# Kernel optimization log

Hardware: AMD Instinct MI355X
Metric: run time of the kernel (lower is better)

## Reference

```python
"""Hybrid streaming encoder trunk, one inference step (DEPTH layers), two request groups sharing weights.

Each layer (macaron, Hymba-style parallel head groups):
  x += 0.5 * SwiGLU_a(RMSNorm(x))
  h  = RMSNorm(x); z = h @ w_in  (one combined projection, columns = [q | k | v | u])
       head group A: sliding-window GQA (window 128 rounded to whole chunks, chunk-causal) with
                     per-head attention sinks, QK-norm and partial rotary on first quarter of head dims
       head group B: multi-scale causal pooling mixer on u (windows 2/4/8/16 per channel group),
                     (mean - u) -> per-group linear map -> per-channel scale
  x += concat(A, B) @ w_out
  x += 0.5 * SwiGLU_b(RMSNorm(x))
  x += sigmoid(RMSNorm(x) @ w_pe_gate) * (p[i] @ w_pe_up)

Inputs:
  x_prompt (BATCH, SEQ, D_MODEL), x_sample (DEC_BATCH, DEC_SEQ, D_MODEL)
  p_prompt (DEPTH, BATCH, SEQ, 256), p_sample (DEPTH, DEC_BATCH, DEC_SEQ, 256)
  cache_k, cache_v (DEPTH, DEC_BATCH, min(WINDOW, PAST_LEN), N_KV_HEADS, HEAD_DIM): post-norm/rotary keys, values
  state_pool (DEPTH, DEC_BATCH, POOL_HIST, POOL_WIDTH): last 15 pooling-mixer input rows
  per-layer weights stacked on a leading DEPTH axis.
Output tuple:
  (y_prompt (BATCH, SEQ, D_MODEL), y_sample (DEC_BATCH, DEC_SEQ, D_MODEL),
   new_k_prompt (DEPTH, BATCH, WINDOW, N_KV_HEADS, HEAD_DIM), new_v_prompt (same),
   new_pool_prompt (DEPTH, BATCH, POOL_HIST, POOL_WIDTH),
   new_k_sample (DEPTH, DEC_BATCH, WINDOW, N_KV_HEADS, HEAD_DIM), new_v_sample (same),
   new_pool_sample (DEPTH, DEC_BATCH, POOL_HIST, POOL_WIDTH))
"""
import jax, jax.numpy as jnp
from jax import lax

D_MODEL = 1024
BATCH = 32
SEQ = 2048
DEPTH = 2
DEC_BATCH = 32
DEC_SEQ = 64
PAST_LEN = 4096

CHUNK = 64
PE_DIM = 256
HEAD_DIM = 64
ATTN_WIDTH = D_MODEL // 2
N_HEADS = ATTN_WIDTH // HEAD_DIM
N_KV_HEADS = max(1, N_HEADS // 4)
GQA_GROUP = N_HEADS // N_KV_HEADS
POOL_WIDTH = D_MODEL - ATTN_WIDTH
POOL_WINDOWS = (2, 4, 8, 16)
N_POOL_GROUPS = len(POOL_WINDOWS)
POOL_GROUP = POOL_WIDTH // N_POOL_GROUPS
POOL_HIST = max(POOL_WINDOWS) - 1
MIX_WIDTH = ATTN_WIDTH + POOL_WIDTH
WINDOW = 128
WIN_CHUNKS = WINDOW // CHUNK
ROPE_DIM = HEAD_DIM // 4
ROPE_THETA = 500000.0
D_FF = ((8 * D_MODEL // 3 + 255) // 256) * 256
EPS = 1e-6
NEG = -1e30
Q_COLS = N_HEADS * HEAD_DIM
KV_COLS = N_KV_HEADS * HEAD_DIM
IN_COLS = Q_COLS + 2 * KV_COLS + POOL_WIDTH


def rmsnorm(x, g):
    xf = x.astype(jnp.float32)
    y = xf * lax.rsqrt(jnp.mean(xf * xf, axis=-1, keepdims=True) + EPS)
    return (y * g.astype(jnp.float32)).astype(x.dtype)


def swiglu(h, w_in, w_out):
    gate, up = jnp.split(h @ w_in, 2, axis=-1)
    return (jax.nn.silu(gate) * up) @ w_out


def rope_partial(x, pos):
    half = ROPE_DIM // 2
    inv = jnp.power(jnp.float32(ROPE_THETA), -jnp.arange(half, dtype=jnp.float32) / half)
    ang = pos.astype(jnp.float32)[:, None] * inv[None, :]
    cos = jnp.cos(ang)[:, None, :]
    sin = jnp.sin(ang)[:, None, :]
    xf = x.astype(jnp.float32)
    x1, x2, rest = xf[..., :half], xf[..., half:ROPE_DIM], xf[..., ROPE_DIM:]
    out = jnp.concatenate([x1 * cos - x2 * sin, x2 * cos + x1 * sin, rest], axis=-1)
    return out.astype(x.dtype)


def mixer_inputs(h, w_in, q_norm, k_norm, pos):
    B, T, _ = h.shape
    z = h @ w_in
    q, k, v, u = jnp.split(z, [Q_COLS, Q_COLS + KV_COLS, Q_COLS + 2 * KV_COLS], axis=-1)
    q = rope_partial(rmsnorm(q.reshape(B, T, N_HEADS, HEAD_DIM), q_norm), pos)
    k = rope_partial(rmsnorm(k.reshape(B, T, N_KV_HEADS, HEAD_DIM), k_norm), pos)
    v = v.reshape(B, T, N_KV_HEADS, HEAD_DIM)
    return q, k, v, u


def attend(q, k, v, valid, sinks):
    B, N, Lq = q.shape[:3]
    qg = q.reshape(B, N, Lq, N_KV_HEADS, GQA_GROUP, HEAD_DIM)
    s = jnp.einsum('bnqhgd,bnshd->bnhgqs', qg, k).astype(jnp.float32) * (HEAD_DIM ** -0.5)
    s = jnp.where(valid[None, :, None, None, None, :], s, NEG)
    sink = jnp.broadcast_to(sinks.astype(jnp.float32).reshape(1, 1, N_KV_HEADS, GQA_GROUP, 1, 1),
                            s.shape[:-1] + (1,))
    pr = jax.nn.softmax(jnp.concatenate([s, sink], axis=-1), axis=-1)[..., :-1]
    o = jnp.einsum('bnhgqs,bnshd->bnqhgd', pr.astype(v.dtype), v)
    return o.reshape(B, N, Lq, ATTN_WIDTH)


def window_attn_prompt(q, k, v, sinks):
    B, T = q.shape[:2]
    NC = T // CHUNK
    pad = WIN_CHUNKS * CHUNK

    def band(x):
        xp = jnp.pad(x, ((0, 0), (pad, 0), (0, 0), (0, 0)))
        xc = xp.reshape(B, NC + WIN_CHUNKS, CHUNK, N_KV_HEADS, HEAD_DIM)
        return jnp.concatenate([xc[:, j:j + NC] for j in range(WIN_CHUNKS + 1)], axis=2)

    kb, vb = band(k), band(v)
    key_pos = (jnp.arange(NC)[:, None] * CHUNK - pad
               + jnp.arange((WIN_CHUNKS + 1) * CHUNK)[None, :])
    o = attend(q.reshape(B, NC, CHUNK, N_HEADS, HEAD_DIM), kb, vb, key_pos >= 0, sinks)
    return o.reshape(B, T, ATTN_WIDTH)


def window_attn_cached(q, k_all, v_all, sinks):
    B, T = q.shape[:2]
    Lk = k_all.shape[1]
    o = attend(q[:, None], k_all[:, None], v_all[:, None], jnp.ones((1, Lk), dtype=bool), sinks)
    return o.reshape(B, T, ATTN_WIDTH)


def pool_mix(u_ext, pos, w_pool, pool_scale):
    B = u_ext.shape[0]
    T = pos.shape[0]
    uf = u_ext.astype(jnp.float32)
    cs = jnp.concatenate([jnp.zeros_like(uf[:, :1]), lax.cumsum(uf, axis=1)], axis=1)
    end = cs[:, POOL_HIST + 1:]
    means = []
    for gi, w in enumerate(POOL_WINDOWS):
        sl = slice(gi * POOL_GROUP, (gi + 1) * POOL_GROUP)
        start = cs[:, POOL_HIST + 1 - w:POOL_HIST + 1 - w + T, sl]
        cnt = jnp.minimum(pos + 1, w).astype(jnp.float32)[:, None]
        means.append((end[..., sl] - start) / cnt)
    d = (jnp.concatenate(means, axis=-1) - uf[:, POOL_HIST:]).astype(u_ext.dtype)
    d = d.reshape(B, T, N_POOL_GROUPS, POOL_GROUP)
    y = jnp.einsum('btgc,gcd->btgd', d, w_pool).reshape(B, T, POOL_WIDTH)
    return y * pool_scale


def run_layer(x, pe, pos, k_hist, v_hist, u_hist, wts, i):
    x = x + 0.5 * swiglu(rmsnorm(x, wts['norm_ffa'][i]), wts['w_ffa_in'][i], wts['w_ffa_out'][i])
    h = rmsnorm(x, wts['norm_mix'][i])
    q, k, v, u = mixer_inputs(h, wts['w_in'][i], wts['q_norm'][i], wts['k_norm'][i], pos)
    if k_hist is None:
        a = window_attn_prompt(q, k, v, wts['sinks'][i])
        k_all, v_all = k, v
        u_ext = jnp.pad(u, ((0, 0), (POOL_HIST, 0), (0, 0)))
    else:
        k_all = jnp.concatenate([k_hist, k], axis=1)
        v_all = jnp.concatenate([v_hist, v], axis=1)
        a = window_attn_cached(q, k_all, v_all, wts['sinks'][i])
        u_ext = jnp.concatenate([u_hist, u], axis=1)
    m = pool_mix(u_ext, pos, wts['w_pool'][i], wts['pool_scale'][i])
    x = x + jnp.concatenate([a, m], axis=-1) @ wts['w_out'][i]
    x = x + 0.5 * swiglu(rmsnorm(x, wts['norm_ffb'][i]), wts['w_ffb_in'][i], wts['w_ffb_out'][i])
    gate = jax.nn.sigmoid(rmsnorm(x, wts['norm_pe'][i]) @ wts['w_pe_gate'][i])
    x = x + gate * (pe @ wts['w_pe_up'][i])
    return x, k_all[:, -WINDOW:], v_all[:, -WINDOW:], u_ext[:, -POOL_HIST:]


def setup_inputs(seed: int = 0) -> dict:
    key = jax.random.key(seed)
    ks = iter(jax.random.split(key, 32))

    def nrm(shape, scale):
        return jax.random.normal(next(ks), shape, jnp.float32) * scale

    win_rows = min(WINDOW, PAST_LEN)
    return {
        "x_prompt": nrm((BATCH, SEQ, D_MODEL), 1.0),
        "x_sample": nrm((DEC_BATCH, DEC_SEQ, D_MODEL), 1.0),
        "p_prompt": nrm((DEPTH, BATCH, SEQ, PE_DIM), 1.0),
        "p_sample": nrm((DEPTH, DEC_BATCH, DEC_SEQ, PE_DIM), 1.0),
        "cache_k": nrm((DEPTH, DEC_BATCH, win_rows, N_KV_HEADS, HEAD_DIM), 1.0),
        "cache_v": nrm((DEPTH, DEC_BATCH, win_rows, N_KV_HEADS, HEAD_DIM), 1.0),
        "state_pool": nrm((DEPTH, DEC_BATCH, POOL_HIST, POOL_WIDTH), 1.0),
        "norm_ffa": 1.0 + nrm((DEPTH, D_MODEL), 0.05),
        "w_ffa_in": nrm((DEPTH, D_MODEL, 2 * D_FF), D_MODEL ** -0.5),
        "w_ffa_out": nrm((DEPTH, D_FF, D_MODEL), D_FF ** -0.5),
        "norm_mix": 1.0 + nrm((DEPTH, D_MODEL), 0.05),
        "w_in": nrm((DEPTH, D_MODEL, IN_COLS), D_MODEL ** -0.5),
        "q_norm": 1.0 + nrm((DEPTH, HEAD_DIM), 0.05),
        "k_norm": 1.0 + nrm((DEPTH, HEAD_DIM), 0.05),
        "sinks": nrm((DEPTH, N_HEADS), 1.0),
        "w_pool": nrm((DEPTH, N_POOL_GROUPS, POOL_GROUP, POOL_GROUP), POOL_GROUP ** -0.5),
        "pool_scale": 1.0 + nrm((DEPTH, POOL_WIDTH), 0.05),
        "w_out": nrm((DEPTH, MIX_WIDTH, D_MODEL), MIX_WIDTH ** -0.5),
        "norm_ffb": 1.0 + nrm((DEPTH, D_MODEL), 0.05),
        "w_ffb_in": nrm((DEPTH, D_MODEL, 2 * D_FF), D_MODEL ** -0.5),
        "w_ffb_out": nrm((DEPTH, D_FF, D_MODEL), D_FF ** -0.5),
        "norm_pe": 1.0 + nrm((DEPTH, D_MODEL), 0.05),
        "w_pe_gate": nrm((DEPTH, D_MODEL, D_MODEL), D_MODEL ** -0.5),
        "w_pe_up": nrm((DEPTH, PE_DIM, D_MODEL), PE_DIM ** -0.5),
    }


def reference(x_prompt, x_sample, p_prompt, p_sample, cache_k, cache_v, state_pool,
              norm_ffa, w_ffa_in, w_ffa_out, norm_mix, w_in, q_norm, k_norm, sinks,
              w_pool, pool_scale, w_out, norm_ffb, w_ffb_in, w_ffb_out,
              norm_pe, w_pe_gate, w_pe_up):
    wts = dict(norm_ffa=norm_ffa, w_ffa_in=w_ffa_in, w_ffa_out=w_ffa_out,
               norm_mix=norm_mix, w_in=w_in, q_norm=q_norm, k_norm=k_norm, sinks=sinks,
               w_pool=w_pool, pool_scale=pool_scale, w_out=w_out,
               norm_ffb=norm_ffb, w_ffb_in=w_ffb_in, w_ffb_out=w_ffb_out,
               norm_pe=norm_pe, w_pe_gate=w_pe_gate, w_pe_up=w_pe_up)
    pos_p = jnp.arange(x_prompt.shape[1], dtype=jnp.int32)
    pos_s = PAST_LEN + jnp.arange(x_sample.shape[1], dtype=jnp.int32)
    xp, xs = x_prompt, x_sample
    kp, vp, up, ksm, vsm, usm = [], [], [], [], [], []
    for i in range(DEPTH):
        xp, k1, v1, u1 = run_layer(xp, p_prompt[i], pos_p, None, None, None, wts, i)
        xs, k2, v2, u2 = run_layer(xs, p_sample[i], pos_s, cache_k[i], cache_v[i], state_pool[i], wts, i)
        kp.append(k1); vp.append(v1); up.append(u1)
        ksm.append(k2); vsm.append(v2); usm.append(u2)
    return (xp, xs, jnp.stack(kp), jnp.stack(vp), jnp.stack(up),
            jnp.stack(ksm), jnp.stack(vsm), jnp.stack(usm))
```

## Files before the change

kernel.hip:

```cpp
#include <hip/hip_runtime.h>
#include <hip/hip_cooperative_groups.h>
#include <cstdio>
#include <cstdint>
namespace cg = cooperative_groups;
__device__ __forceinline__ int tid_of(int wv) { return wv * 64 + (int)__builtin_amdgcn_mbcnt_hi(~0u, __builtin_amdgcn_mbcnt_lo(~0u, 0u)); }
namespace pg8 {
#define PG8_LAS __attribute__((address_space(3)))
typedef unsigned short bf16_t;
typedef short bf16x8 __attribute__((ext_vector_type(8)));
typedef float f32x4 __attribute__((ext_vector_type(4)));
typedef unsigned u32x4 __attribute__((ext_vector_type(4)));
constexpr int BM = 256, BK = 64, HALF = 128, HTB = HALF * BK * 2  , STAGE_BYTES = 8 * HTB, NXCD = 8, WGM = 8;

__host__ __device__ __forceinline__ int lds_byte(int r, int c) { const int st = (r >> 4) * 2 + (c >> 5), rr = r & 15, cc = c & 31, ob = rr * 64 + cc * 2; return st * 1024 + (ob ^ (((ob >> 9) & 1) << 5)); }
__host__ __device__ __forceinline__ void stage_rc(int b, int& R, int& C) { const int st = b / 1024, sb = b % 1024, swz = sb ^ (((sb >> 9) & 1) << 5); R = (st >> 1) * 16 + swz / 64; C = (st & 1) * 32 + (swz % 64) / 2; }
__host__ __device__ __forceinline__ int perm32(int rho) { const int n = rho >> 4, i = rho & 15; return 8 * (i >> 2) + 4 * n + (i & 3); }

struct Unit { int pm, pn; };
struct Gemm { const bf16_t* A; const bf16_t* Bt; int M, N, K; };

struct StaticOrder {
    int nM, nN, nwg, G, c;
    __host__ __device__ void init(int M, int N, int G_, int c_) { nM = M / BM; nN = N / BM; nwg = nM * nN; G = G_; c = c_; }
    __host__ __device__ bool next(int i, Unit& u) const {
        const int L = i * G + c; if (L >= nwg) return false;
        int wgid = L; { const int q = nwg / NXCD, r = nwg % NXCD, xcd = wgid % NXCD, off = wgid / NXCD; wgid = (xcd < r ? xcd * (q + 1) : r * (q + 1) + (xcd - r) * q) + off; }
        const int nig = WGM * nN, gid = wgid / nig, fm = gid * WGM, gsz = (nM - fm) < WGM ? (nM - fm) : WGM;
        u.pm = fm + ((wgid % nig) % gsz); u.pn = (wgid % nig) / gsz; return true;
    }
    __device__ __forceinline__ void a_ready(const Unit&) const {}
    __device__ __forceinline__ void done(const Unit&) const {}
};
__device__ __forceinline__ unsigned cvt_pk_bf16(float lo, float hi) { unsigned r; asm volatile("v_cvt_pk_bf16_f32 %0, %1, %2" : "=v"(r) : "v"(lo), "v"(hi)); return r; }
typedef float f32x2 __attribute__((ext_vector_type(2)));
template <class Epi, class Sched, bool ALIGN_EPI = false, bool SP2 = false>
__device__ __forceinline__ void gemm_phase(PG8_LAS unsigned char* lds, const Gemm g, const Sched& S, const Epi& E, int wv) {
    int tid_ = tid_of(wv); asm volatile("" : "+v"(tid_));
    const int tid = tid_, wid = __builtin_amdgcn_readfirstlane(tid >> 6), lane = tid & 63, wr = wid >> 2, wc = wid & 3, fr = lane & 15, fq = lane >> 4;
    const int K = g.K, nt = K / BK;
    unsigned voffA[2], voffB[2];
#pragma unroll
    for (int i = 0; i < 2; ++i) { int R, C; stage_rc(tid * 16 + i * 8192, R, C); const int Rb = Epi::PERM ? ((R & ~31) + perm32(R & 31)) : R;
        voffA[i] = (unsigned)(R * K + C) * 2u; voffB[i] = (unsigned)(Rb * K + C) * 2u; }
    const size_t kstep = (size_t)(BK * 2);
    const size_t hstep = (size_t)HALF * K * 2;
    const size_t tstep = 2 * hstep;
    const unsigned ldsw = (unsigned)wid * 1024u;
    const int aoff = lds_byte(wr * 64 + fr, fq * 8), boff = lds_byte(wc * 32 + fr, fq * 8);
#define PG8_SA(b, h) (((b) * 2 + (h)) * HTB)
#define PG8_SB(b, h) ((4 + (b) * 2 + (h)) * HTB)
#define PG8_STAGE(bufoff, gbase, voff) do { _Pragma("unroll") for (int _i = 0; _i < 2; ++_i) \
        __builtin_amdgcn_global_load_lds((const unsigned*)((const char*)(gbase) + (voff)[_i]), (PG8_LAS unsigned*)(lds + (bufoff) + ldsw + _i * 8192), 16, 0, 0); } while (0)
#define PG8_LDA(dst, b, h) do { _Pragma("unroll") for (int m = 0; m < 4; ++m) _Pragma("unroll") for (int k = 0; k < 2; ++k) dst[m][k] = *(const PG8_LAS bf16x8*)(lds + PG8_SA(b, h) + aoff + m * 2048 + k * 1024); } while (0)
#define PG8_LDB(dst, b, h) do { _Pragma("unroll") for (int n = 0; n < 2; ++n) _Pragma("unroll") for (int k = 0; k < 2; ++k) dst[n][k] = *(const PG8_LAS bf16x8*)(lds + PG8_SB(b, h) + boff + n * 2048 + k * 1024); } while (0)
#define PG8_MMA(ai, bj, At, Bt) do { __builtin_amdgcn_s_setprio(1); _Pragma("unroll") for (int m = 0; m < 4; ++m) _Pragma("unroll") for (int n = 0; n < 2; ++n) _Pragma("unroll") for (int k = 0; k < 2; ++k) \
        acc[ai][bj][m][n] = __builtin_amdgcn_mfma_f32_16x16x32_bf16(Bt[n][k], At[m][k], acc[ai][bj][m][n], 0, 0, 0); __builtin_amdgcn_s_setprio(0); } while (0)
#define PG8_WAIT_V(n) asm volatile("s_waitcnt vmcnt(" #n ")" ::: "memory")
#define PG8_WAIT_L(n) asm volatile("s_waitcnt lgkmcnt(" #n ")" ::: "memory")
#define PG8_BAR __builtin_amdgcn_s_barrier()
#define PG8_SCHED __builtin_amdgcn_sched_barrier(0)
    Unit cur, nxt; int ui = 0;
    if (!S.next(0, cur)) return;
    f32x4 acc[2][2][4][2];
#pragma unroll
    for (int a = 0; a < 2; ++a)
#pragma unroll
        for (int b = 0; b < 2; ++b)
#pragma unroll
            for (int m = 0; m < 4; ++m)
#pragma unroll
                for (int n = 0; n < 2; ++n) acc[a][b][m][n] = (f32x4){0.f, 0.f, 0.f, 0.f};
    bf16x8 At[4][2], B0[2][2], B1[2][2];
    const char* cA = (const char*)g.A + (size_t)cur.pm * tstep; const char* cB = (const char*)g.Bt + (size_t)cur.pn * tstep;
    S.a_ready(cur);
    if constexpr (SP2) {
        PG8_STAGE(PG8_SB(0, 0), cB, voffB); PG8_STAGE(PG8_SB(0, 1), cB + hstep, voffB); PG8_STAGE(PG8_SA(0, 0), cA, voffA); PG8_STAGE(PG8_SA(0, 1), cA + hstep, voffA);
        if (wr == 1) PG8_BAR;
        PG8_WAIT_V(2); PG8_BAR;
        PG8_STAGE(PG8_SB(1, 0), cB + kstep, voffB); PG8_STAGE(PG8_SA(1, 0), cA + kstep, voffA); PG8_STAGE(PG8_SB(1, 1), cB + hstep + kstep, voffB);
        PG8_WAIT_V(6); PG8_BAR;
    } else {
        PG8_STAGE(PG8_SB(0, 0), cB, voffB); PG8_STAGE(PG8_SA(0, 0), cA, voffA); PG8_STAGE(PG8_SB(0, 1), cB + hstep, voffB); PG8_STAGE(PG8_SA(0, 1), cA + hstep, voffA);
        if (wr == 1) PG8_BAR;
        PG8_WAIT_V(4); PG8_BAR;
        PG8_STAGE(PG8_SB(1, 0), cB + kstep, voffB); PG8_STAGE(PG8_SA(1, 0), cA + kstep, voffA); PG8_STAGE(PG8_SB(1, 1), cB + hstep + kstep, voffB);
        PG8_WAIT_V(6); PG8_BAR;
    }
    for (;;) {
        const bool has_next = S.next(ui + 1, nxt);
        const char* nA = has_next ? (const char*)g.A + (size_t)nxt.pm * tstep : cA; const char* nB = has_next ? (const char*)g.Bt + (size_t)nxt.pn * tstep : cB;
        for (int t = 0; t < nt; t += 2) {
            const bool last = (t == nt - 2);
            const char* a1 = cA + (size_t)(t + 1) * kstep;
            const char* a2 = last ? nA : cA + (size_t)(t + 2) * kstep; const char* b2 = last ? nB : cB + (size_t)(t + 2) * kstep;
            const char* a3 = a2 + kstep; const char* b3 = b2 + kstep;
            if (last && has_next) S.a_ready(nxt);
            if constexpr (SP2) {
            PG8_LDB(B0, 0, 0); PG8_LDB(B1, 0, 1); PG8_SCHED; PG8_LDA(At, 0, 0); PG8_STAGE(PG8_SA(1, 1), a1 + hstep, voffA);
            PG8_WAIT_V(8); PG8_WAIT_L(0); PG8_BAR; PG8_MMA(0, 0, At, B0); PG8_MMA(0, 1, At, B1); PG8_BAR; PG8_SCHED;
            PG8_LDA(At, 0, 1); PG8_STAGE(PG8_SB(0, 0), b2, voffB); PG8_STAGE(PG8_SB(0, 1), b2 + hstep, voffB); PG8_STAGE(PG8_SA(0, 0), a2, voffA);
            PG8_WAIT_V(8); PG8_WAIT_L(0); PG8_BAR; PG8_MMA(1, 0, At, B0); PG8_MMA(1, 1, At, B1); PG8_BAR; PG8_SCHED;
            PG8_LDB(B0, 1, 0); PG8_LDB(B1, 1, 1); PG8_SCHED; PG8_LDA(At, 1, 0); PG8_STAGE(PG8_SA(0, 1), a2 + hstep, voffA);
            PG8_WAIT_V(8); PG8_WAIT_L(0); PG8_BAR; PG8_MMA(0, 0, At, B0); PG8_MMA(0, 1, At, B1); PG8_BAR; PG8_SCHED;
            PG8_LDA(At, 1, 1); PG8_STAGE(PG8_SB(1, 0), b3, voffB); PG8_STAGE(PG8_SB(1, 1), b3 + hstep, voffB); PG8_STAGE(PG8_SA(1, 0), a3, voffA);
            PG8_WAIT_V(8); PG8_WAIT_L(0); PG8_BAR; PG8_MMA(1, 0, At, B0); PG8_MMA(1, 1, At, B1); PG8_BAR; PG8_SCHED;
            } else {
            PG8_LDB(B0, 0, 0); PG8_SCHED; PG8_LDA(At, 0, 0); PG8_STAGE(PG8_SA(1, 1), a1 + hstep, voffA);
            PG8_WAIT_L(8); PG8_BAR; PG8_WAIT_L(0); PG8_MMA(0, 0, At, B0); PG8_BAR; PG8_SCHED;
            PG8_LDB(B1, 0, 1); PG8_STAGE(PG8_SB(0, 0), b2, voffB);
            PG8_BAR; PG8_WAIT_L(0); PG8_MMA(0, 1, At, B1); PG8_BAR;
            PG8_LDA(At, 0, 1); PG8_STAGE(PG8_SA(0, 0), a2, voffA);
            PG8_BAR; PG8_WAIT_L(0); PG8_MMA(1, 0, At, B0); PG8_BAR; PG8_SCHED;
            PG8_STAGE(PG8_SB(0, 1), b2 + hstep, voffB);
            PG8_WAIT_V(6); PG8_BAR; PG8_MMA(1, 1, At, B1); PG8_BAR;
            PG8_LDB(B0, 1, 0); PG8_SCHED; PG8_LDA(At, 1, 0); PG8_STAGE(PG8_SA(0, 1), a2 + hstep, voffA);
            PG8_WAIT_L(8); PG8_BAR; PG8_WAIT_L(0); PG8_MMA(0, 0, At, B0); PG8_BAR; PG8_SCHED;
            PG8_LDB(B1, 1, 1); PG8_STAGE(PG8_SB(1, 0), b3, voffB);
            PG8_BAR; PG8_WAIT_L(0); PG8_MMA(0, 1, At, B1); PG8_BAR;
            PG8_LDA(At, 1, 1); PG8_STAGE(PG8_SA(1, 0), a3, voffA);
            PG8_BAR; PG8_WAIT_L(0); PG8_MMA(1, 0, At, B0); PG8_BAR; PG8_SCHED;
            PG8_STAGE(PG8_SB(1, 1), b3 + hstep, voffB);
            PG8_WAIT_V(6); PG8_BAR; PG8_MMA(1, 1, At, B1); PG8_BAR;
            }
        }
        if constexpr (ALIGN_EPI) { if (wr == 0) PG8_BAR; }
        if constexpr (!Epi::AFTER_DRAIN) { E(acc, cur, wr, wc, fr, fq); S.done(cur); }
        if (!has_next) break;
#pragma unroll
        for (int a = 0; a < 2; ++a)
#pragma unroll
            for (int b = 0; b < 2; ++b)
#pragma unroll
                for (int m = 0; m < 4; ++m)
#pragma unroll
                    for (int n = 0; n < 2; ++n) acc[a][b][m][n] = (f32x4){0.f, 0.f, 0.f, 0.f};
        cur = nxt; cA = nA; cB = nB; ++ui;
        if constexpr (ALIGN_EPI) { if (wr == 1) PG8_BAR; }
    }
    PG8_WAIT_V(0);
    if constexpr (!ALIGN_EPI) { if (wr == 0) PG8_BAR; }
    PG8_BAR;
    if constexpr (Epi::AFTER_DRAIN) { E.fused(acc, cur, wr, wc, fr, fq, lds, wid, lane); S.done(cur); }
#undef PG8_SA
#undef PG8_SB
#undef PG8_STAGE
#undef PG8_LDA
#undef PG8_LDB
#undef PG8_MMA
#undef PG8_WAIT_V
#undef PG8_WAIT_L
#undef PG8_BAR
#undef PG8_SCHED
}
}

#define LAS __attribute__((address_space(3)))
using pg8::f32x4; using pg8::u32x4; using pg8::bf16_t; using pg8::bf16x8; using pg8::Unit;
typedef float f32x2 __attribute__((ext_vector_type(2)));
typedef __bf16 bf16x2_t __attribute__((ext_vector_type(2)));
typedef unsigned u32x2 __attribute__((ext_vector_type(2)));
constexpr int DM = 1024, DFF = 2816, NFF2 = 5632, NIN = 1280, PED = 256;
constexpr int MP = 65536, MS = 2048, MT = MP + MS;
constexpr int NB = 32, SEQ = 2048, DSEQ = 64, NLAYER = 2;
constexpr float EPS = 1e-6f, LOG2E = 1.4426950408889634f;
constexpr size_t MiB = 1u << 20;
constexpr size_t WL_FFA_IN = 0, WL_FFA_OUT = 11 * MiB, WL_IN = WL_FFA_OUT + 5 * MiB + MiB / 2, WL_OUT = WL_IN + 2 * MiB + MiB / 2, WL_FFB_IN = WL_OUT + 2 * MiB,
                 WL_FFB_OUT = WL_FFB_IN + 11 * MiB, WL_PEG = WL_FFB_OUT + 5 * MiB + MiB / 2, WL_PEU = WL_PEG + 2 * MiB, WL_POOL = WL_PEU + MiB / 2, WL_STRIDE = 41 * MiB;
static_assert(WL_POOL + 131072 <= WL_STRIDE, "weights map");
constexpr size_t WS_W = 0, WS_XB = 82 * MiB, WS_ACT = 214 * MiB, WS_Z = WS_ACT, WS_MIX = WS_ACT + 165 * MiB, WS_U = WS_ACT, WS_PB = 577 * MiB, WS_SSQ = 643 * MiB, WS_ROPE = 646 * MiB, WS_BAR = 646 * MiB + 512 * 1024, WS_XB2 = 647 * MiB, WS_U2 = 779 * MiB, WS_END = 911 * MiB;
static_assert((size_t)MT * DM * 2 == 132 * MiB && (size_t)MT * DFF * 2 == 363 * MiB && (size_t)MT * NIN * 2 == 165 * MiB && (size_t)2 * MT * PED * 2 == 66 * MiB, "buffer sizes");
constexpr size_t O_Y = 0, O_KP = (size_t)MT * DM, O_VP = O_KP + 1048576, O_UP = O_VP + 1048576, O_KS = O_UP + 491520, O_VS = O_KS + 1048576, O_US = O_VS + 1048576, O_END = O_US + 491520;

struct Params {
    const float* in[24]; float* out; unsigned char* ws;
};
enum { I_XP = 0, I_XS, I_PP, I_PS, I_CK, I_CV, I_SP, I_NFFA, I_WFFA_IN, I_WFFA_OUT, I_NMIX, I_WIN, I_QN, I_KN, I_SINK, I_WPOOL, I_PSCALE, I_WOUT, I_NFFB, I_WFFB_IN, I_WFFB_OUT, I_NPE, I_WPEG, I_WPEU };

__device__ __forceinline__ unsigned pk2(float lo, float hi) { f32x2 v = {lo, hi}; bf16x2_t b = __builtin_convertvector(v, bf16x2_t); return __builtin_bit_cast(unsigned, b); }
__device__ __forceinline__ float bflo(unsigned w) { return __uint_as_float(w << 16); }
__device__ __forceinline__ float bfhi(unsigned w) { return __uint_as_float(w & 0xffff0000u); }
__device__ __forceinline__ float rstd_of(const float* ssq, int row) { return __builtin_amdgcn_rsqf(ssq[row] * (1.0f / 1024.0f) + EPS); }
__device__ __forceinline__ float silu_f(float g) { return g * __builtin_amdgcn_rcpf(1.0f + __builtin_amdgcn_exp2f(-LOG2E * g)); }
__device__ __forceinline__ float sigm_f(float g) { return __builtin_amdgcn_rcpf(1.0f + __builtin_amdgcn_exp2f(-LOG2E * g)); }
__device__ __forceinline__ float wave_sum(float v) {
#pragma unroll
    for (int o = 1; o < 64; o <<= 1) v += __shfl_xor(v, o);
    return v;
}

struct EpiSwiglu {
    static constexpr bool PERM = true, AFTER_DRAIN = false;
    bf16_t* act; const float* ssq;
    __device__ __forceinline__ void operator()(const f32x4 (&acc)[2][2][4][2], const Unit& u, int wr, int wc, int fr, int fq) const {
        const int row0 = u.pm * 256 + wr * 64 + fr, col0 = u.pn * 128 + wc * 32 + 8 * fq;
#pragma unroll
        for (int ai = 0; ai < 2; ++ai)
#pragma unroll
            for (int m = 0; m < 4; ++m) {
                const int row = row0 + ai * 128 + m * 16; const float rs = rstd_of(ssq, row);
                const f32x4 g0 = acc[ai][0][m][0] * rs, g1 = acc[ai][0][m][1] * rs, u0 = acc[ai][1][m][0] * rs, u1 = acc[ai][1][m][1] * rs;
                u32x4 w;
                w.x = pk2(silu_f(g0[0]) * u0[0], silu_f(g0[1]) * u0[1]); w.y = pk2(silu_f(g0[2]) * u0[2], silu_f(g0[3]) * u0[3]);
                w.z = pk2(silu_f(g1[0]) * u1[0], silu_f(g1[1]) * u1[1]); w.w = pk2(silu_f(g1[2]) * u1[2], silu_f(g1[3]) * u1[3]);
                *(u32x4*)(act + (size_t)row * DFF + col0) = w;
            }
    }
};
struct EpiStore {
    static constexpr bool PERM = true, AFTER_DRAIN = false;
    bf16_t* O; int ldc; const float* ssq;
    __device__ __forceinline__ void operator()(const f32x4 (&acc)[2][2][4][2], const Unit& u, int wr, int wc, int fr, int fq) const {
        const int row0 = u.pm * 256 + wr * 64 + fr, col0 = u.pn * 256 + wc * 32 + 8 * fq;
#pragma unroll
        for (int ai = 0; ai < 2; ++ai)
#pragma unroll
            for (int m = 0; m < 4; ++m) {
                const int row = row0 + ai * 128 + m * 16; const float rs = ssq ? rstd_of(ssq, row) : 1.0f;
#pragma unroll
                for (int bj = 0; bj < 2; ++bj) {
                    const f32x4 v0 = acc[ai][bj][m][0] * rs, v1 = acc[ai][bj][m][1] * rs;
                    u32x4 w; w.x = pk2(v0[0], v0[1]); w.y = pk2(v0[2], v0[3]); w.z = pk2(v1[0], v1[1]); w.w = pk2(v1[2], v1[3]);
                    *(u32x4*)(O + (size_t)row * ldc + col0 + bj * 128) = w;
                }
            }
    }
};
template <int MODE> struct EpiResid {
    static constexpr bool PERM = true, AFTER_DRAIN = false;
    const bf16_t* xi; bf16_t* xo; float* yout; float* ssq_next; float scale; const bf16_t* U; const float* ssq_cur;
    __device__ __forceinline__ void operator()(const f32x4 (&acc)[2][2][4][2], const Unit& u, int wr, int wc, int fr, int fq) const {
        const int row0 = u.pm * 256 + wr * 64 + fr, col0 = u.pn * 256 + wc * 32 + 8 * fq;
#pragma unroll
        for (int ai = 0; ai < 2; ++ai)
#pragma unroll
            for (int m = 0; m < 4; ++m) {
                const int row = row0 + ai * 128 + m * 16; const size_t off = (size_t)row * DM + col0;
                const float rs = (MODE == 1) ? rstd_of(ssq_cur, row) : 0.f; float ss = 0.f;
#pragma unroll
                for (int bj = 0; bj < 2; ++bj) {
                    const u32x4 xw = *(const u32x4*)(xi + off + bj * 128);
                    f32x4 a0 = acc[ai][bj][m][0], a1 = acc[ai][bj][m][1];
                    if (MODE == 1) {
                        const u32x4 uu = *(const u32x4*)(U + off + bj * 128);
                        a0[0] = sigm_f(a0[0] * rs) * bflo(uu.x); a0[1] = sigm_f(a0[1] * rs) * bfhi(uu.x); a0[2] = sigm_f(a0[2] * rs) * bflo(uu.y); a0[3] = sigm_f(a0[3] * rs) * bfhi(uu.y);
                        a1[0] = sigm_f(a1[0] * rs) * bflo(uu.z); a1[1] = sigm_f(a1[1] * rs) * bfhi(uu.z); a1[2] = sigm_f(a1[2] * rs) * bflo(uu.w); a1[3] = sigm_f(a1[3] * rs) * bfhi(uu.w);
                    } else { a0 = a0 * scale; a1 = a1 * scale; }
                    const f32x4 v0 = (f32x4){bflo(xw.x), bfhi(xw.x), bflo(xw.y), bfhi(xw.y)} + a0, v1 = (f32x4){bflo(xw.z), bfhi(xw.z), bflo(xw.w), bfhi(xw.w)} + a1;
                    if (yout) { *(f32x4*)(yout + off + bj * 128) = v0; *(f32x4*)(yout + off + bj * 128 + 4) = v1; }
                    else {
                        u32x4 w; w.x = pk2(v0[0], v0[1]); w.y = pk2(v0[2], v0[3]); w.z = pk2(v1[0], v1[1]); w.w = pk2(v1[2], v1[3]);
                        *(u32x4*)(xo + off + bj * 128) = w;
                        ss += (v0[0] * v0[0] + v0[1] * v0[1]) + (v0[2] * v0[2] + v0[3] * v0[3]) + (v1[0] * v1[0] + v1[1] * v1[1]) + (v1[2] * v1[2] + v1[3] * v1[3]);
                    }
                }
                if (!yout) { ss += __shfl_xor(ss, 16); ss += __shfl_xor(ss, 32);
                    if (fq == 0) __hip_atomic_fetch_add(ssq_next + row, ss, __ATOMIC_RELAXED, __HIP_MEMORY_SCOPE_AGENT); }
                if (m & 1) asm volatile("" ::: "memory");
            }
    }
};

__device__ __forceinline__ void transpose_item(const float* W, int K, int N, bf16_t* WT, const float* gk, int mode, LAS float* scr_, int item, int lane) {
    LAS unsigned* scr = (LAS unsigned*)scr_;
    const int nblk = N / 64, kb = item / nblk, nb = item % nblk, k0 = 64 * kb, n0 = 64 * nb;
    const int sc = (mode == 1) ? (((n0 >> 7) & 1) * DFF + (n0 >> 8) * 128 + (n0 & 127)) : n0;
    const float* src = W + (size_t)k0 * N + sc + lane;
    float va[32], vb[32];
#pragma unroll
    for (int kp = 0; kp < 32; ++kp) { va[kp] = src[(size_t)(2 * kp) * N]; vb[kp] = src[(size_t)(2 * kp + 1) * N]; }
#pragma unroll
    for (int kp = 0; kp < 32; ++kp) {
        float a = va[kp], b = vb[kp];
        if (gk) { a *= gk[k0 + 2 * kp]; b *= gk[k0 + 2 * kp + 1]; }
        scr[kp * 65 + lane] = pk2(a, b);
    }
    asm volatile("s_waitcnt lgkmcnt(0)" ::: "memory");
    const int c = lane & 7;
#pragma unroll
    for (int j = 0; j < 8; ++j) { const int r = (lane >> 3) + 8 * j; const LAS unsigned* q = scr + (4 * c) * 65 + r;
        u32x4 o; o.x = q[0]; o.y = q[65]; o.z = q[130]; o.w = q[195];
        *(u32x4*)(WT + (size_t)(n0 + r) * K + k0 + 8 * c) = o; }
    asm volatile("s_waitcnt lgkmcnt(0)" ::: "memory");
}
__device__ __forceinline__ float rope_inv(int i) {
    return i == 0 ? 1.0f : i == 1 ? 0.1939227432012558f : i == 2 ? 0.03760603070259094f : i == 3 ? 0.007292664609849453f : i == 4 ? 0.0014142135623842478f : i == 5 ? 0.00027424818836152554f : i == 6 ? 5.3182957344688475e-05f : 1.0313385246263351e-05f;
}
__device__ __forceinline__ void sincos_d(float angf, float& c, float& s) {
    const double a = (double)angf; const double n = __builtin_rint(a * 0.63661977236758134308);
    const double r = __builtin_fma(-n, 1.5707963267948966192, a) - n * 6.123233995736766e-17; const double r2 = r * r;
    double sp = -7.6471637318198164759e-13; sp = sp * r2 + 1.6059043836821614599e-10; sp = sp * r2 - 2.5052108385441718775e-8; sp = sp * r2 + 2.7557319223985890653e-6; sp = sp * r2 - 1.9841269841269841270e-4; sp = sp * r2 + 8.3333333333333333333e-3; sp = sp * r2 - 1.6666666666666666667e-1;
    const double sn = r + r * r2 * sp;
    double cp = 4.7794773323873852974e-14; cp = cp * r2 - 1.1470745597729724714e-11; cp = cp * r2 + 2.0876756987868098979e-9; cp = cp * r2 - 2.7557319223985890653e-7; cp = cp * r2 + 2.4801587301587301587e-5; cp = cp * r2 - 1.3888888888888888889e-3; cp = cp * r2 + 4.1666666666666666667e-2; cp = cp * r2 - 0.5;
    const double cs = 1.0 + r2 * cp;
    const int q = ((int)n) & 3;
    const double cc = (q == 0) ? cs : (q == 1) ? -sn : (q == 2) ? -cs : sn;
    const double ss = (q == 0) ? sn : (q == 1) ? cs : (q == 2) ? -sn : -cs;
    c = (float)cc; s = (float)ss;
}
__device__ __forceinline__ void prologue(const Params& p, LAS unsigned char* L, int wv) {
    const int tid = tid_of(wv), lane = tid & 63, wave = __builtin_amdgcn_readfirstlane(tid >> 6);
    const int G = gridDim.x, gw = blockIdx.x * 8 + wave, NGW = G * 8; const int gt = blockIdx.x * 512 + tid, NGT = G * 512;
    LAS float* scr = (LAS float*)(L + wave * 16384);
    unsigned char* ws = p.ws;
    constexpr int I_FI = 16 * 88, I_FO = 44 * 16, I_IN = 16 * 20, I_O = 16 * 16, I_PG = 16 * 16, I_PU = 4 * 16;
    constexpr int PER_LAYER = 2 * I_FI + 2 * I_FO + I_IN + I_O + I_PG + I_PU;
    for (int it = gw; it < NLAYER * PER_LAYER; it += NGW) {
        const int l = it / PER_LAYER; int r = it % PER_LAYER; unsigned char* wl = ws + WS_W + (size_t)l * WL_STRIDE;
        if (r < I_FI) { transpose_item(p.in[I_WFFA_IN] + (size_t)l * DM * NFF2, DM, NFF2, (bf16_t*)(wl + WL_FFA_IN), p.in[I_NFFA] + l * DM, 1, scr, r, lane); continue; } r -= I_FI;
        if (r < I_FI) { transpose_item(p.in[I_WFFB_IN] + (size_t)l * DM * NFF2, DM, NFF2, (bf16_t*)(wl + WL_FFB_IN), p.in[I_NFFB] + l * DM, 1, scr, r, lane); continue; } r -= I_FI;
        if (r < I_FO) { transpose_item(p.in[I_WFFA_OUT] + (size_t)l * DFF * DM, DFF, DM, (bf16_t*)(wl + WL_FFA_OUT), nullptr, 0, scr, r, lane); continue; } r -= I_FO;
        if (r < I_FO) { transpose_item(p.in[I_WFFB_OUT] + (size_t)l * DFF * DM, DFF, DM, (bf16_t*)(wl + WL_FFB_OUT), nullptr, 0, scr, r, lane); continue; } r -= I_FO;
        if (r < I_IN) { transpose_item(p.in[I_WIN] + (size_t)l * DM * NIN, DM, NIN, (bf16_t*)(wl + WL_IN), p.in[I_NMIX] + l * DM, 0, scr, r, lane); continue; } r -= I_IN;
        if (r < I_O) { transpose_item(p.in[I_WOUT] + (size_t)l * DM * DM, DM, DM, (bf16_t*)(wl + WL_OUT), nullptr, 0, scr, r, lane); continue; } r -= I_O;
        if (r < I_PG) { transpose_item(p.in[I_WPEG] + (size_t)l * DM * DM, DM, DM, (bf16_t*)(wl + WL_PEG), p.in[I_NPE] + l * DM, 0, scr, r, lane); continue; } r -= I_PG;
        transpose_item(p.in[I_WPEU] + (size_t)l * PED * DM, PED, DM, (bf16_t*)(wl + WL_PEU), nullptr, 0, scr, r, lane);
    }
    for (int t = gt; t < NLAYER * 4 * 128 * 16; t += NGT) {
        const int ko = t & 15, n = (t >> 4) & 127, g = (t >> 11) & 3, l = t >> 13;
        const float* src = p.in[I_WPOOL] + ((size_t)(l * 4 + g) * 128 + 8 * ko) * 128 + n; const float sc = p.in[I_PSCALE][l * 512 + g * 128 + n];
        u32x4 o; o.x = pk2(src[0] * sc, src[128] * sc); o.y = pk2(src[256] * sc, src[384] * sc); o.z = pk2(src[512] * sc, src[640] * sc); o.w = pk2(src[768] * sc, src[896] * sc);
        *(u32x4*)((bf16_t*)(ws + WS_W + (size_t)l * WL_STRIDE + WL_POOL) + ((size_t)g * 128 + n) * 128 + 8 * ko) = o;
    }
    bf16_t* xb = (bf16_t*)(ws + WS_XB); float* ssq = (float*)(ws + WS_SSQ);
    for (int m0 = 4 * gw; m0 < MT; m0 += 4 * NGW) {
        const float* xr = (m0 < MP) ? p.in[I_XP] + (size_t)m0 * DM : p.in[I_XS] + (size_t)(m0 - MP) * DM;
        f32x4 v[4][4];
#pragma unroll
        for (int r = 0; r < 4; ++r)
#pragma unroll
            for (int j = 0; j < 4; ++j) v[r][j] = *((const f32x4*)(xr + (size_t)r * DM) + lane + 64 * j);
#pragma unroll
        for (int r = 0; r < 4; ++r) {
            float sq = 0.f;
#pragma unroll
            for (int j = 0; j < 4; ++j) sq += (v[r][j][0] * v[r][j][0] + v[r][j][1] * v[r][j][1]) + (v[r][j][2] * v[r][j][2] + v[r][j][3] * v[r][j][3]);
            sq = wave_sum(sq);
#pragma unroll
            for (int j = 0; j < 4; ++j) { u32x2 o; o.x = pk2(v[r][j][0], v[r][j][1]); o.y = pk2(v[r][j][2], v[r][j][3]); *((u32x2*)(xb + (size_t)(m0 + r) * DM) + lane + 64 * j) = o; }
            if (lane == 0) ssq[m0 + r] = sq;
        }
    }
    for (int t = gt; t < 8 * MT / 4; t += NGT) *((f32x4*)(ssq + MT) + t) = (f32x4){0.f, 0.f, 0.f, 0.f};
    bf16_t* pb = (bf16_t*)(ws + WS_PB);
    for (int t0 = gt; t0 < NLAYER * MT * 32; t0 += 4 * NGT) {
        f32x4 a[4], b[4]; size_t dsto[4];
#pragma unroll
        for (int u = 0; u < 4; ++u) {
            const int t = min(t0 + u * NGT, NLAYER * MT * 32 - 1);
            const int o8 = t & 31, m = (t >> 5) % MT, l = (t >> 5) / MT;
            const float* src = ((m < MP) ? p.in[I_PP] + ((size_t)l * MP + m) * PED : p.in[I_PS] + ((size_t)l * MS + (m - MP)) * PED) + 8 * o8;
            a[u] = *(const f32x4*)src; b[u] = *(const f32x4*)(src + 4); dsto[u] = ((size_t)l * MT + m) * PED + 8 * o8;
        }
#pragma unroll
        for (int u = 0; u < 4; ++u) { u32x4 o; o.x = pk2(a[u][0], a[u][1]); o.y = pk2(a[u][2], a[u][3]); o.z = pk2(b[u][0], b[u][1]); o.w = pk2(b[u][2], b[u][3]); *(u32x4*)(pb + dsto[u]) = o; }
    }
    float* rope = (float*)(ws + WS_ROPE);
    for (int t = gt; t < 2112 * 8; t += NGT) {
        const int i = t & 7, idx = t >> 3, pos = idx < 2048 ? idx : 4096 + idx - 2048;
        const float ang = (float)pos * rope_inv(i); float c, s; sincos_d(ang, c, s);
        rope[idx * 16 + i] = c; rope[idx * 16 + 8 + i] = s;
    }
}

constexpr int KROW = 72, DROW = 520;
constexpr int LK_OFF = 0, LV_OFF = 2 * 192 * KROW * 2, LMIX_END = 2 * LV_OFF;
static_assert(LMIX_END <= 131072 && 64 * DROW * 2 <= 131072, "mixer LDS");
typedef short v4i16_t __attribute__((ext_vector_type(4)));
__device__ __forceinline__ u32x2 tr_read(const LAS unsigned char* q) { const v4i16_t r = __builtin_amdgcn_ds_read_tr16_b64_v4i16((LAS v4i16_t*)q); return __builtin_bit_cast(u32x2, r); }
__device__ __forceinline__ bf16x8 pack8(const float* v) { u32x4 w; w.x = pk2(v[0], v[1]); w.y = pk2(v[2], v[3]); w.z = pk2(v[4], v[5]); w.w = pk2(v[6], v[7]); return __builtin_bit_cast(bf16x8, w); }
__device__ __forceinline__ void unpack8(u32x4 w, float* v) { v[0] = bflo(w.x); v[1] = bfhi(w.x); v[2] = bflo(w.y); v[3] = bfhi(w.y); v[4] = bflo(w.z); v[5] = bfhi(w.z); v[6] = bflo(w.w); v[7] = bfhi(w.w); }

template <int W> __device__ __forceinline__ void pool_stage(const Params& p, const bf16_t* z, int layer, bool is_s, int b, int c, int tok0, int g, int half, int lane, LAS unsigned char* L) {
    const int oct = lane & 15, tq = lane >> 4, c0 = 128 * g + 8 * oct, t0 = 32 * half + 8 * tq;
    const float* sp = p.in[I_SP] + ((size_t)layer * NB + b) * 15 * 512 + c0;
    u32x4 raw[W + 7];
#pragma unroll
    for (int j = 0; j < W + 7; ++j) {
        const int t = t0 - (W - 1) + j;
        u32x4 r = {0u, 0u, 0u, 0u};
        if (t >= 0 || (!is_s && c * 64 + t >= 0)) r = *(const u32x4*)(z + (size_t)(tok0 + t) * NIN + 768 + c0);
        else if (is_s) { const f32x4 a = *(const f32x4*)(sp + (15 + t) * 512), bb = *(const f32x4*)(sp + (15 + t) * 512 + 4); r.x = pk2(a[0], a[1]); r.y = pk2(a[2], a[3]); r.z = pk2(bb[0], bb[1]); r.w = pk2(bb[2], bb[3]); }
        raw[j] = r;
    }
    float sum[8];
#pragma unroll
    for (int i = 0; i < 8; ++i) sum[i] = 0.f;
#pragma unroll
    for (int j = 0; j < W - 1; ++j) { float u[8]; unpack8(raw[j], u);
#pragma unroll
        for (int i = 0; i < 8; ++i) sum[i] += u[i]; }
#pragma unroll
    for (int ti = 0; ti < 8; ++ti) {
        const int t = t0 + ti; float u[8], ul[8], d[8]; unpack8(raw[W - 1 + ti], u); unpack8(raw[ti], ul);
        const int cnt = is_s ? W : min(c * 64 + t + 1, W); const float rc = 1.0f / (float)cnt;
#pragma unroll
        for (int i = 0; i < 8; ++i) { sum[i] += u[i]; d[i] = sum[i] * rc - u[i]; sum[i] -= ul[i]; }
        *(LAS bf16x8*)(L + (t * DROW + c0) * 2) = pack8(d);
        if (t >= 49 && (is_s || c == 31)) { float* o = p.out + (is_s ? O_US : O_UP) + (((size_t)layer * NB + b) * 15 + (t - 49)) * 512 + c0;
            *(f32x4*)o = (f32x4){u[0], u[1], u[2], u[3]}; *(f32x4*)(o + 4) = (f32x4){u[4], u[5], u[6], u[7]}; }
    }
}

__device__ __forceinline__ void mixer_unit(const Params& p, int layer, int cu, LAS unsigned char* L, int wv) {
    int tid_ = tid_of(wv); asm volatile("" : "+v"(tid_));
    const int tid = tid_, lane = tid & 63, wave = __builtin_amdgcn_readfirstlane(tid >> 6);
    const bool is_s = cu >= 1024;
    const int b = is_s ? cu - 1024 : (cu >> 5), c = is_s ? 0 : (cu & 31);
    const int tok0 = is_s ? MP + b * 64 : b * SEQ + c * 64;
    const int kstart = is_s ? 0 : (c >= 2 ? 0 : (2 - c) * 64);
    const int pidx0 = is_s ? 2048 : c * 64;
    const bf16_t* z = (const bf16_t*)(p.ws + WS_Z); bf16_t* mix = (bf16_t*)(p.ws + WS_MIX);
    const float* rope = (const float*)(p.ws + WS_ROPE);
    const int q16 = lane & 15, quad = lane >> 4, h = wave, kvhq = h >> 2;
    const int piece = tid & 31, rsub = tid >> 5, sub = piece & 7, kvh = (piece >> 3) & 1; const bool isK = piece < 16;
    const int klo = is_s ? 128 : kstart, npass = (192 - klo) >> 4;
    u32x4 raw[12], qraw[4][2];
#pragma unroll
    for (int ps = 0; ps < 12; ++ps) if (ps < npass) raw[ps] = *(const u32x4*)(z + (size_t)(tok0 + klo + 16 * ps + rsub - 128) * NIN + 512 + piece * 8);
    if (is_s) {
#pragma unroll 1
        for (int ps = 0; ps < 8; ++ps) {
            const int kk = 16 * ps + rsub; const size_t o = ((((size_t)layer * NB + b) * 128 + kk) * 2 + kvh) * 64 + sub * 8;
            const float* src = (isK ? p.in[I_CK] : p.in[I_CV]) + o;
            const f32x4 a0 = *(const f32x4*)src, a1 = *(const f32x4*)(src + 4);
            float v[8] = {a0[0], a0[1], a0[2], a0[3], a1[0], a1[1], a1[2], a1[3]};
            *(LAS bf16x8*)(L + (isK ? LK_OFF : LV_OFF) + ((kvh * 192 + kk) * KROW + sub * 8) * 2) = pack8(v);
            if (kk >= 64) { float* dst = p.out + (isK ? O_KS : O_VS) + ((((size_t)layer * NB + b) * 128 + (kk - 64)) * 2 + kvh) * 64 + sub * 8; *(f32x4*)dst = a0; *(f32x4*)(dst + 4) = a1; }
        }
    }
    {
        float kn[8];
#pragma unroll
        for (int i = 0; i < 8; ++i) kn[i] = p.in[I_KN][layer * 64 + sub * 8 + i];
#pragma unroll
        for (int ps = 0; ps < 12; ++ps) if (ps < npass) {
            const int kk = klo + 16 * ps + rsub;
            float v[8]; unpack8(raw[ps], v);
            float ss = 0.f;
#pragma unroll
            for (int i = 0; i < 8; ++i) ss += v[i] * v[i];
            ss += __shfl_xor(ss, 1); ss += __shfl_xor(ss, 2); ss += __shfl_xor(ss, 4);
            const float rs = __builtin_amdgcn_rsqf(ss * (1.0f / 64.0f) + EPS);
            float pv[8];
#pragma unroll
            for (int i = 0; i < 8; ++i) { if (isK) v[i] = v[i] * rs * kn[i]; pv[i] = __shfl_xor(v[i], 1); }
            if (isK && sub < 2) {
                const float* rt = rope + (size_t)(pidx0 + kk - 128) * 16;
                const f32x4 c0 = *(const f32x4*)rt, c1 = *(const f32x4*)(rt + 4), s0 = *(const f32x4*)(rt + 8), s1 = *(const f32x4*)(rt + 12);
#pragma unroll
                for (int i = 0; i < 8; ++i) { const float cs = i < 4 ? c0[i & 3] : c1[i & 3], sn = i < 4 ? s0[i & 3] : s1[i & 3]; v[i] = (sub == 0) ? v[i] * cs - pv[i] * sn : v[i] * cs + pv[i] * sn; }
            }
            *(LAS bf16x8*)(L + (isK ? LK_OFF : LV_OFF) + ((kvh * 192 + kk) * KROW + sub * 8) * 2) = pack8(v);
            int orow = -1;
            if (is_s) orow = kk - 64; else if (c >= 30 && kk >= 128) orow = (c - 30) * 64 + (kk - 128);
            if (orow >= 0) {
                float* dst = p.out + (isK ? (is_s ? O_KS : O_KP) : (is_s ? O_VS : O_VP)) + ((((size_t)layer * NB + b) * 128 + orow) * 2 + kvh) * 64 + sub * 8;
                *(f32x4*)dst = (f32x4){v[0], v[1], v[2], v[3]}; *(f32x4*)(dst + 4) = (f32x4){v[4], v[5], v[6], v[7]};
            }
        }
    }
#pragma unroll
    for (int qb = 0; qb < 4; ++qb) { const bf16_t* qp = z + (size_t)(tok0 + 16 * qb + q16) * NIN + h * 64 + 8 * quad; qraw[qb][0] = *(const u32x4*)qp; qraw[qb][1] = *(const u32x4*)(qp + 32); }
    bf16x8 qf[4][2];
    {
        float gq0[8], gq1[8];
#pragma unroll
        for (int i = 0; i < 8; ++i) { gq0[i] = p.in[I_QN][layer * 64 + 8 * quad + i]; gq1[i] = p.in[I_QN][layer * 64 + 32 + 8 * quad + i]; }
        constexpr float QS = 0.125f * LOG2E;
#pragma unroll
        for (int qb = 0; qb < 4; ++qb) {
            float v0[8], v1[8]; unpack8(qraw[qb][0], v0); unpack8(qraw[qb][1], v1);
            float ss = 0.f;
#pragma unroll
            for (int i = 0; i < 8; ++i) ss += v0[i] * v0[i] + v1[i] * v1[i];
            ss += __shfl_xor(ss, 16); ss += __shfl_xor(ss, 32);
            const float rs = __builtin_amdgcn_rsqf(ss * (1.0f / 64.0f) + EPS);
            float pv[8];
#pragma unroll
            for (int i = 0; i < 8; ++i) { v0[i] = v0[i] * rs * gq0[i]; v1[i] = v1[i] * rs * gq1[i] * QS; pv[i] = __shfl_xor(v0[i], 16); }
            if (quad < 2) {
                const float* rt = rope + (size_t)(pidx0 + 16 * qb + q16) * 16;
                const f32x4 c0 = *(const f32x4*)rt, c1 = *(const f32x4*)(rt + 4), s0 = *(const f32x4*)(rt + 8), s1 = *(const f32x4*)(rt + 12);
#pragma unroll
                for (int i = 0; i < 8; ++i) { const float cs = i < 4 ? c0[i & 3] : c1[i & 3], sn = i < 4 ? s0[i & 3] : s1[i & 3]; v0[i] = (quad == 0) ? v0[i] * cs - pv[i] * sn : v0[i] * cs + pv[i] * sn; }
            }
#pragma unroll
            for (int i = 0; i < 8; ++i) v0[i] *= QS;
            qf[qb][0] = pack8(v0); qf[qb][1] = pack8(v1);
        }
    }
    __syncthreads();
    {
        const float sinkv = p.in[I_SINK][layer * 8 + h] * LOG2E;
        const LAS unsigned char* Kb = L + LK_OFF + ((kvhq * 192 + q16) * KROW + 8 * quad) * 2;
        const LAS unsigned char* Vb = L + LV_OFF + ((kvhq * 192 + 4 * quad + (q16 >> 2)) * KROW + 4 * (q16 & 3)) * 2;
#pragma unroll
        for (int pr = 0; pr < 2; ++pr) {
            f32x4 s[2][12];
#pragma unroll
            for (int kt = 0; kt < 12; ++kt) {
                if (16 * kt >= kstart) {
                    const bf16x8 k0 = *(const LAS bf16x8*)(Kb + kt * 16 * KROW * 2), k1 = *(const LAS bf16x8*)(Kb + kt * 16 * KROW * 2 + 64);
#pragma unroll
                    for (int e = 0; e < 2; ++e) { s[e][kt] = __builtin_amdgcn_mfma_f32_16x16x32_bf16(k0, qf[2 * pr + e][0], (f32x4){0.f, 0.f, 0.f, 0.f}, 0, 0, 0);
                        s[e][kt] = __builtin_amdgcn_mfma_f32_16x16x32_bf16(k1, qf[2 * pr + e][1], s[e][kt], 0, 0, 0); }
                } else { s[0][kt] = (f32x4){-1e30f, -1e30f, -1e30f, -1e30f}; s[1][kt] = s[0][kt]; }
            }
            float inv[2];
#pragma unroll
            for (int e = 0; e < 2; ++e) {
                float mx = sinkv;
#pragma unroll
                for (int kt = 0; kt < 12; ++kt) mx = fmaxf(fmaxf(mx, fmaxf(s[e][kt][0], s[e][kt][1])), fmaxf(s[e][kt][2], s[e][kt][3]));
                mx = fmaxf(mx, __shfl_xor(mx, 16)); mx = fmaxf(mx, __shfl_xor(mx, 32));
                float l = 0.f;
#pragma unroll
                for (int kt = 0; kt < 12; ++kt)
#pragma unroll
                    for (int j = 0; j < 4; ++j) { s[e][kt][j] = __builtin_amdgcn_exp2f(s[e][kt][j] - mx); l += s[e][kt][j]; }
                l += __shfl_xor(l, 16); l += __shfl_xor(l, 32);
                l += __builtin_amdgcn_exp2f(sinkv - mx);
                inv[e] = 1.0f / l;
            }
            f32x4 o[2][4];
#pragma unroll
            for (int e = 0; e < 2; ++e)
#pragma unroll
                for (int dt = 0; dt < 4; ++dt) o[e][dt] = (f32x4){0.f, 0.f, 0.f, 0.f};
#pragma unroll
            for (int si = 0; si < 6; ++si) {
                if (32 * si >= kstart) {
                    bf16x8 pf[2];
#pragma unroll
                    for (int e = 0; e < 2; ++e) { u32x4 pw; pw.x = pk2(s[e][2 * si][0], s[e][2 * si][1]); pw.y = pk2(s[e][2 * si][2], s[e][2 * si][3]); pw.z = pk2(s[e][2 * si + 1][0], s[e][2 * si + 1][1]); pw.w = pk2(s[e][2 * si + 1][2], s[e][2 * si + 1][3]); pf[e] = __builtin_bit_cast(bf16x8, pw); }
#pragma unroll
                    for (int dt = 0; dt < 4; ++dt) {
                        const u32x2 a = tr_read(Vb + ((32 * si) * KROW + 16 * dt) * 2), bq = tr_read(Vb + ((32 * si + 16) * KROW + 16 * dt) * 2);
                        const u32x4 vw = {a.x, a.y, bq.x, bq.y}; const bf16x8 vf = __builtin_bit_cast(bf16x8, vw);
#pragma unroll
                        for (int e = 0; e < 2; ++e) o[e][dt] = __builtin_amdgcn_mfma_f32_16x16x32_bf16(vf, pf[e], o[e][dt], 0, 0, 0);
                    }
                }
            }
#pragma unroll
            for (int e = 0; e < 2; ++e) { const int row = tok0 + 16 * (2 * pr + e) + q16;
#pragma unroll
                for (int dt = 0; dt < 4; ++dt) { u32x2 w; w.x = pk2(o[e][dt][0] * inv[e], o[e][dt][1] * inv[e]); w.y = pk2(o[e][dt][2] * inv[e], o[e][dt][3] * inv[e]);
                    *(u32x2*)(mix + (size_t)row * DM + h * 64 + 16 * dt + 4 * quad) = w; } }
        }
    }
    __syncthreads();
    {
        const int g = wave >> 1, half = wave & 1;
        if (g == 0) pool_stage<2>(p, z, layer, is_s, b, c, tok0, g, half, lane, L);
        else if (g == 1) pool_stage<4>(p, z, layer, is_s, b, c, tok0, g, half, lane, L);
        else if (g == 2) pool_stage<8>(p, z, layer, is_s, b, c, tok0, g, half, lane, L);
        else pool_stage<16>(p, z, layer, is_s, b, c, tok0, g, half, lane, L);
    }
    __syncthreads();
    {
        const int g = wave >> 1, th = wave & 1;
        bf16x8 dfr[2][4];
#pragma unroll
        for (int tb = 0; tb < 2; ++tb)
#pragma unroll
            for (int ks = 0; ks < 4; ++ks) dfr[tb][ks] = *(const LAS bf16x8*)(L + ((32 * th + 16 * tb + q16) * DROW + 128 * g + 32 * ks + 8 * quad) * 2);
        const bf16_t* wp = (const bf16_t*)(p.ws + WS_W + (size_t)layer * WL_STRIDE + WL_POOL) + (size_t)g * 128 * 128;
#pragma unroll 2
        for (int nt = 0; nt < 8; ++nt) {
            bf16x8 wf[4];
#pragma unroll
            for (int ks = 0; ks < 4; ++ks) wf[ks] = *(const bf16x8*)(wp + (16 * nt + q16) * 128 + 32 * ks + 8 * quad);
#pragma unroll
            for (int tb = 0; tb < 2; ++tb) {
                f32x4 o = (f32x4){0.f, 0.f, 0.f, 0.f};
#pragma unroll
                for (int ks = 0; ks < 4; ++ks) o = __builtin_amdgcn_mfma_f32_16x16x32_bf16(wf[ks], dfr[tb][ks], o, 0, 0, 0);
                u32x2 ww; ww.x = pk2(o[0], o[1]); ww.y = pk2(o[2], o[3]);
                *(u32x2*)(mix + (size_t)(tok0 + 32 * th + 16 * tb + q16) * DM + 512 + 128 * g + 16 * nt + 4 * quad) = ww;
            }
        }
    }
    __syncthreads();
}

#define XB_TMO      128
#define XB_XCNT(j)  (256  + 64 * (j))
#define XB_XSUB(j)  (1280 + 64 * (j))
#define XB_XGEN(j)  (2304 + 64 * (j))
#define XB_TOP      3328
#define XB_TOPGEN   3392
#define XCD_BAR_WORDS 3456
#define XB_SPIN_CAP (1u << 18)

__device__ __forceinline__ unsigned xb_ld(unsigned* p)              { return __hip_atomic_load(p, __ATOMIC_RELAXED, __HIP_MEMORY_SCOPE_AGENT); }
__device__ __forceinline__ unsigned xb_add(unsigned* p, unsigned v) { return __hip_atomic_fetch_add(p, v, __ATOMIC_RELAXED, __HIP_MEMORY_SCOPE_AGENT); }
__device__ __forceinline__ unsigned xb_xcc_id() { return (unsigned)__builtin_amdgcn_s_getreg((3 << 11) | 20) & 0xFu; }
#define XB_SPIN(cond, bar) do { unsigned _sp = 0; while (cond) { __builtin_amdgcn_s_sleep(1); \
    if ((++_sp & 255u) == 0u) { if (xb_ld(&(bar)[XB_TMO])) break; if (_sp > XB_SPIN_CAP) { atomicAdd(&(bar)[XB_TMO], 1u); break; } } } } while (0)

struct XcdBarrier {
    unsigned* bar; unsigned x;
    volatile LAS unsigned* st;
};

__device__ __forceinline__ XcdBarrier xcd_barrier_post(unsigned* bar, volatile LAS unsigned* st) {
    XcdBarrier b; b.bar = bar; b.x = xb_xcc_id(); b.st = st;
    if (threadIdx.x == 0) (void)xb_add(&bar[XB_XCNT(b.x)], 1u);
    return b;
}
__device__ __forceinline__ void xcd_barrier_complete(unsigned* bar, unsigned x, unsigned& nloc, unsigned& nx) {
    const unsigned G = gridDim.x * gridDim.y * gridDim.z;
    unsigned sum, cnt, mine, sp = 0u;
    for (;;) {
        sum = 0u; cnt = 0u; mine = 0u;
#pragma unroll
        for (unsigned j = 0; j < 16; ++j) { const unsigned c = xb_ld(&bar[XB_XCNT(j)]); sum += c; cnt += (c > 0u) ? 1u : 0u; mine = (j == x) ? c : mine; }
        if (sum == G) break;
        __builtin_amdgcn_s_sleep(1);
        if ((++sp & 255u) == 0u) { if (xb_ld(&bar[XB_TMO])) break; if (sp > XB_SPIN_CAP) { atomicAdd(&bar[XB_TMO], 1u); break; } }
    }
    nloc = mine > 0u ? mine : 1u; nx = cnt > 0u ? cnt : 1u;
}

__device__ __forceinline__ void xcd_barrier(const XcdBarrier& b, bool t0) {
    asm volatile("s_waitcnt vmcnt(0)" ::: "memory");
    __syncthreads();
    if (t0) {
        unsigned* bar = b.bar;
        __builtin_amdgcn_s_waitcnt(0);
        unsigned nloc = b.st[0], nx = b.st[1];
        if (nloc == 0u) { xcd_barrier_complete(bar, b.x, nloc, nx); b.st[0] = nloc; b.st[1] = nx; }
        const unsigned old = xb_add(&bar[XB_XSUB(b.x)], 1u);
        const unsigned gen = old / nloc;
        if (old + 1u == (gen + 1u) * nloc) {
            __builtin_amdgcn_fence(__ATOMIC_RELEASE, "agent");
            asm volatile("s_waitcnt vmcnt(0)" ::: "memory");
            const unsigned og = xb_add(&bar[XB_TOP], 1u);
            const unsigned tg = og / nx;
            if (og + 1u == (tg + 1u) * nx) xb_add(&bar[XB_TOPGEN], 1u);
            else XB_SPIN(xb_ld(&bar[XB_TOPGEN]) == tg, bar);
            __builtin_amdgcn_fence(__ATOMIC_ACQUIRE, "agent");
            xb_add(&bar[XB_XGEN(b.x)], 1u);
            asm volatile("s_waitcnt vmcnt(0)" ::: "memory");
        } else {
            XB_SPIN(xb_ld(&bar[XB_XGEN(b.x)]) == gen, bar);
            __builtin_amdgcn_fence(__ATOMIC_ACQUIRE, "agent");
            asm volatile("s_waitcnt vmcnt(0)" ::: "memory");
        }
    }
    __syncthreads();
}

constexpr int LDS_BYTES = 131072 + 4096;
__global__ void __launch_bounds__(512, 2) hymba_fwd(Params p) {
    extern __shared__ __attribute__((aligned(16))) unsigned char lds_raw[];
    LAS unsigned char* L = (LAS unsigned char*)lds_raw;
    cg::grid_group grid = cg::this_grid();
    const int wv = __builtin_amdgcn_readfirstlane((int)threadIdx.x >> 6);
#define PHASE_VARS size_t oz_ = 0; int ly = layer; asm volatile("" : "+s"(oz_), "+s"(ly)); unsigned char* ws = p.ws + oz_; bf16_t* xb = (bf16_t*)(ws + WS_XB); bf16_t* act = (bf16_t*)(ws + WS_ACT); bf16_t* zb = (bf16_t*)(ws + WS_Z); bf16_t* mixb = (bf16_t*)(ws + WS_MIX); bf16_t* ub = (bf16_t*)(ws + WS_U); \
        float* xres = p.out + O_Y; unsigned char* wl = ws + WS_W + (size_t)ly * WL_STRIDE; float* sq = (float*)(ws + WS_SSQ) + (size_t)ly * 4 * MT; (void)xb; (void)act; (void)zb; (void)mixb; (void)ub; (void)xres; (void)wl; (void)sq;
    const int G = gridDim.x, c = blockIdx.x;
#define XBAR() do { XcdBarrier bar_; bar_.bar = (unsigned*)(p.ws + WS_BAR); bar_.x = xb_xcc_id(); bar_.st = (volatile LAS unsigned*)(L + 131072 + 64); int t_ = tid_of(wv); asm volatile("" : "+v"(t_)); xcd_barrier(bar_, t_ == 0); } while (0)
    volatile LAS unsigned* bst = (volatile LAS unsigned*)(L + 131072 + 64);
    if (threadIdx.x == 0) { bst[0] = 0u; bst[1] = 0u; }
    __syncthreads();
    (void)xcd_barrier_post((unsigned*)(p.ws + WS_BAR), bst);
    prologue(p, L, wv);
    grid.sync();
#pragma unroll 1
    for (int layer = 0; layer < NLAYER; ++layer) {
        { PHASE_VARS pg8::Gemm g{ly == 0 ? xb : (const bf16_t*)(ws + WS_XB2), (const bf16_t*)(wl + WL_FFA_IN), MT, NFF2, DM}; pg8::StaticOrder S; S.init(MT, NFF2, G, c); EpiSwiglu E{act, sq};
          pg8::gemm_phase<EpiSwiglu, pg8::StaticOrder, true, true>(L, g, S, E, wv); }
        XBAR();
        { PHASE_VARS pg8::Gemm g{act, (const bf16_t*)(wl + WL_FFA_OUT), MT, DM, DFF}; pg8::StaticOrder S; S.init(MT, DM, G, c);
          EpiResid<0> E{ly == 0 ? xb : (const bf16_t*)(ws + WS_XB2), xb, nullptr, sq + MT, 0.5f, nullptr, nullptr};
          pg8::gemm_phase<EpiResid<0>, pg8::StaticOrder, true, true>(L, g, S, E, wv); }
        XBAR();
        { PHASE_VARS pg8::Gemm g{xb, (const bf16_t*)(wl + WL_IN), MT, NIN, DM}; pg8::StaticOrder S; S.init(MT, NIN, G, c); EpiStore E{zb, NIN, sq + MT};
          pg8::gemm_phase<EpiStore, pg8::StaticOrder, true, true>(L, g, S, E, wv); }
        XBAR();
#pragma unroll 1
        for (int cu = c; cu < 1056; cu += G) { int Gl = G; asm volatile("" : "+s"(Gl)); const int un = (Gl == 256 && cu < 1024) ? ((cu & 255) << 2) + (cu >> 8) : cu; mixer_unit(p, layer, un, L, wv); }
        XBAR();
        { PHASE_VARS pg8::Gemm g{mixb, (const bf16_t*)(wl + WL_OUT), MT, DM, DM}; pg8::StaticOrder S; S.init(MT, DM, G, c);
          EpiResid<0> E{xb, xb, nullptr, sq + 2 * MT, 1.0f, nullptr, nullptr};
          pg8::gemm_phase<EpiResid<0>, pg8::StaticOrder, true, true>(L, g, S, E, wv); }
        XBAR();
        { PHASE_VARS pg8::Gemm g{xb, (const bf16_t*)(wl + WL_FFB_IN), MT, NFF2, DM}; pg8::StaticOrder S; S.init(MT, NFF2, G, c); EpiSwiglu E{act, sq + 2 * MT};
          pg8::gemm_phase<EpiSwiglu, pg8::StaticOrder, true, true>(L, g, S, E, wv); }
        XBAR();
        { PHASE_VARS pg8::Gemm g{act, (const bf16_t*)(wl + WL_FFB_OUT), MT, DM, DFF}; pg8::StaticOrder S; S.init(MT, DM, G, c);
          EpiResid<0> E{xb, xb, nullptr, sq + 3 * MT, 0.5f, nullptr, nullptr};
          pg8::gemm_phase<EpiResid<0>, pg8::StaticOrder, true, true>(L, g, S, E, wv); }
        int Gf = G, cf = c; asm volatile("" : "+s"(Gf), "+s"(cf));
        if (Gf == 256 ? cf >= 32 : true) { PHASE_VARS pg8::Gemm g{(const bf16_t*)(ws + WS_PB) + (size_t)ly * MT * PED, (const bf16_t*)(wl + WL_PEU), MT, DM, PED}; pg8::StaticOrder S;
          if (Gf == 256) S.init(MT, DM, 224, cf - 32); else S.init(MT, DM, Gf, cf);
          EpiStore E{(bf16_t*)(ws + WS_U2), DM, nullptr};
          pg8::gemm_phase<EpiStore, pg8::StaticOrder, true, true>(L, g, S, E, wv); }
        XBAR();
        { PHASE_VARS pg8::Gemm g{xb, (const bf16_t*)(wl + WL_PEG), MT, DM, DM}; pg8::StaticOrder S; S.init(MT, DM, G, c);
          EpiResid<1> E{xb, (bf16_t*)(ws + WS_XB2), ly + 1 < NLAYER ? nullptr : xres, sq + 4 * MT, 1.0f, (const bf16_t*)(ws + WS_U2), sq + 3 * MT};
          pg8::gemm_phase<EpiResid<1>, pg8::StaticOrder, true, true>(L, g, S, E, wv); }
        if (layer + 1 < NLAYER) XBAR();
    }
}

extern "C" void kernel_launch(void* const* d_in, const int* in_sizes, int n_in, void* d_out, int out_size, void* d_ws, size_t ws_size, hipStream_t stream) {
    static int grid = 0;
    if (grid == 0) {
        if (n_in != 24 || in_sizes[0] != MP * DM || (size_t)out_size != O_END || ws_size < WS_END) { fprintf(stderr, "kernel_launch: unexpected shapes (n_in %d, in0 %d, out %d, ws %zu)\n", n_in, n_in > 0 ? in_sizes[0] : -1, out_size, ws_size); grid = -1; return; }
        int dev = 0, cus = 0, per_cu = 0;
        if (hipGetDevice(&dev) != hipSuccess || hipDeviceGetAttribute(&cus, hipDeviceAttributeMultiprocessorCount, dev) != hipSuccess) { grid = -1; return; }
        if (hipFuncSetAttribute((const void*)hymba_fwd, hipFuncAttributeMaxDynamicSharedMemorySize, LDS_BYTES) != hipSuccess) { fprintf(stderr, "kernel_launch: hipFuncSetAttribute failed\n"); grid = -1; return; }
        if (hipOccupancyMaxActiveBlocksPerMultiprocessor(&per_cu, (const void*)hymba_fwd, 512, LDS_BYTES) != hipSuccess || per_cu < 1) { fprintf(stderr, "kernel_launch: occupancy query says %d\n", per_cu); per_cu = 1; }
        (void)hipGetLastError();
        grid = cus * 1;
    }
    if (grid < 0) return;
    if (hipMemsetAsync((char*)d_ws + WS_BAR, 0, 16384, stream) != hipSuccess) { fprintf(stderr, "kernel_launch: memset of the barrier words failed\n"); return; }
    Params p{};
    for (int i = 0; i < 24; ++i) p.in[i] = (const float*)d_in[i];
    p.out = (float*)d_out; p.ws = (unsigned char*)d_ws;
    void* args[] = {&p};
    hipError_t e = hipLaunchCooperativeKernel((const void*)hymba_fwd, dim3(grid), dim3(512), args, LDS_BYTES, stream);
    if (e != hipSuccess) fprintf(stderr, "kernel_launch: cooperative launch failed: %s (grid %d)\n", hipGetErrorString(e), grid);
}
```

Baseline: 6.389 ms.

## Defer weight conversion into idle workgroup tails of GEMM phases

Splits the monolithic prologue into a masked prep routine. The full-grid prologue now converts only the input activations and the first FFN weights. The remaining weight transposes, rope tables and p conversion are done by workgroups that sit idle at the tail of each GEMM phase, before the next barrier, so the conversion overlaps with work that is already running. Kernel argument pointers are stashed in LDS and read back with readfirstlane, and epilogue lane indices are recomputed locally, both to reduce SGPR/VGPR pressure. The risk is that this depends on the grid being 256 and on specific unit counts leaving those blocks idle, and the deferred prep could extend a phase if the tail is not actually free.

```diff
diff --git a/kernel.hip b/kernel.hip
--- a/kernel.hip
+++ b/kernel.hip
@@ -171,6 +171,15 @@
 static_assert((size_t)MT * DM * 2 == 132 * MiB && (size_t)MT * DFF * 2 == 363 * MiB && (size_t)MT * NIN * 2 == 165 * MiB && (size_t)2 * MT * PED * 2 == 66 * MiB, "buffer sizes");
 constexpr size_t O_Y = 0, O_KP = (size_t)MT * DM, O_VP = O_KP + 1048576, O_UP = O_VP + 1048576, O_KS = O_UP + 491520, O_VS = O_KS + 1048576, O_US = O_VS + 1048576, O_END = O_US + 491520;
 
+__device__ __forceinline__ unsigned long long ldp_(__attribute__((address_space(3))) unsigned char* L, int i) {
+    unsigned z_ = 0u; asm volatile("" : "+v"(z_));
+    const unsigned long long v = *(volatile __attribute__((address_space(3))) unsigned long long*)(L + 131072 + 256 + 8 * i + z_);
+    const unsigned lo = __builtin_amdgcn_readfirstlane((unsigned)v), hi = __builtin_amdgcn_readfirstlane((unsigned)(v >> 32));
+    return ((unsigned long long)hi << 32) | lo;
+}
+#define PIN(i) ((const float*)ldp_(L, (i)))
+#define PWS ((unsigned char*)ldp_(L, 24))
+#define POUT ((float*)ldp_(L, 25))
 struct Params {
     const float* in[24]; float* out; unsigned char* ws;
 };
@@ -191,7 +200,8 @@
 struct EpiSwiglu {
     static constexpr bool PERM = true, AFTER_DRAIN = false;
     bf16_t* act; const float* ssq;
-    __device__ __forceinline__ void operator()(const f32x4 (&acc)[2][2][4][2], const Unit& u, int wr, int wc, int fr, int fq) const {
+    __device__ __forceinline__ void operator()(const f32x4 (&acc)[2][2][4][2], const Unit& u, int wr, int wc, int fr_, int fq_) const {
+        int l_ = (int)__builtin_amdgcn_mbcnt_hi(~0u, __builtin_amdgcn_mbcnt_lo(~0u, 0u)); asm volatile("" : "+v"(l_)); const int fr = l_ & 15, fq = l_ >> 4; (void)fr_; (void)fq_;
         const int row0 = u.pm * 256 + wr * 64 + fr, col0 = u.pn * 128 + wc * 32 + 8 * fq;
 #pragma unroll
         for (int ai = 0; ai < 2; ++ai)
@@ -209,7 +219,8 @@
 struct EpiStore {
     static constexpr bool PERM = true, AFTER_DRAIN = false;
     bf16_t* O; int ldc; const float* ssq;
-    __device__ __forceinline__ void operator()(const f32x4 (&acc)[2][2][4][2], const Unit& u, int wr, int wc, int fr, int fq) const {
+    __device__ __forceinline__ void operator()(const f32x4 (&acc)[2][2][4][2], const Unit& u, int wr, int wc, int fr_, int fq_) const {
+        int l_ = (int)__builtin_amdgcn_mbcnt_hi(~0u, __builtin_amdgcn_mbcnt_lo(~0u, 0u)); asm volatile("" : "+v"(l_)); const int fr = l_ & 15, fq = l_ >> 4; (void)fr_; (void)fq_;
         const int row0 = u.pm * 256 + wr * 64 + fr, col0 = u.pn * 256 + wc * 32 + 8 * fq;
 #pragma unroll
         for (int ai = 0; ai < 2; ++ai)
@@ -228,7 +239,8 @@
 template <int MODE> struct EpiResid {
     static constexpr bool PERM = true, AFTER_DRAIN = false;
     const bf16_t* xi; bf16_t* xo; float* yout; float* ssq_next; float scale; const bf16_t* U; const float* ssq_cur;
-    __device__ __forceinline__ void operator()(const f32x4 (&acc)[2][2][4][2], const Unit& u, int wr, int wc, int fr, int fq) const {
+    __device__ __forceinline__ void operator()(const f32x4 (&acc)[2][2][4][2], const Unit& u, int wr, int wc, int fr_, int fq_) const {
+        int l_ = (int)__builtin_amdgcn_mbcnt_hi(~0u, __builtin_amdgcn_mbcnt_lo(~0u, 0u)); asm volatile("" : "+v"(l_)); const int fr = l_ & 15, fq = l_ >> 4; (void)fr_; (void)fq_;
         const int row0 = u.pm * 256 + wr * 64 + fr, col0 = u.pn * 256 + wc * 32 + 8 * fq;
 #pragma unroll
         for (int ai = 0; ai < 2; ++ai)
@@ -297,68 +309,75 @@
     const double ss = (q == 0) ? sn : (q == 1) ? cs : (q == 2) ? -sn : -cs;
     c = (float)cc; s = (float)ss;
 }
-__device__ __forceinline__ void prologue(const Params& p, LAS unsigned char* L, int wv) {
-    const int tid = tid_of(wv), lane = tid & 63, wave = __builtin_amdgcn_readfirstlane(tid >> 6);
-    const int G = gridDim.x, gw = blockIdx.x * 8 + wave, NGW = G * 8; const int gt = blockIdx.x * 512 + tid, NGT = G * 512;
+enum { PM_FFA_IN = 1, PM_FFB_IN = 2, PM_FFA_OUT = 4, PM_FFB_OUT = 8, PM_WIN = 16, PM_WOUT = 32, PM_PEG = 64, PM_PEU = 128, PM_POOL = 256, PM_P = 512, PM_ROPE = 1024, PM_X = 2048, PM_ALLW = 1023 };
+__device__ __forceinline__ void prep(const Params& p, LAS unsigned char* L, int wv, int vb, int nvb, int l, int mask) {
+    int tid_ = tid_of(wv); asm volatile("" : "+v"(tid_));
+    const int tid = tid_, lane = tid & 63, wave = __builtin_amdgcn_readfirstlane(tid >> 6);
+    const int gw = vb * 8 + wave, NGW = nvb * 8; const int gt = vb * 512 + tid, NGT = nvb * 512;
     LAS float* scr = (LAS float*)(L + wave * 16384);
-    unsigned char* ws = p.ws;
-    constexpr int I_FI = 16 * 88, I_FO = 44 * 16, I_IN = 16 * 20, I_O = 16 * 16, I_PG = 16 * 16, I_PU = 4 * 16;
-    constexpr int PER_LAYER = 2 * I_FI + 2 * I_FO + I_IN + I_O + I_PG + I_PU;
-    for (int it = gw; it < NLAYER * PER_LAYER; it += NGW) {
-        const int l = it / PER_LAYER; int r = it % PER_LAYER; unsigned char* wl = ws + WS_W + (size_t)l * WL_STRIDE;
-        if (r < I_FI) { transpose_item(p.in[I_WFFA_IN] + (size_t)l * DM * NFF2, DM, NFF2, (bf16_t*)(wl + WL_FFA_IN), p.in[I_NFFA] + l * DM, 1, scr, r, lane); continue; } r -= I_FI;
-        if (r < I_FI) { transpose_item(p.in[I_WFFB_IN] + (size_t)l * DM * NFF2, DM, NFF2, (bf16_t*)(wl + WL_FFB_IN), p.in[I_NFFB] + l * DM, 1, scr, r, lane); continue; } r -= I_FI;
-        if (r < I_FO) { transpose_item(p.in[I_WFFA_OUT] + (size_t)l * DFF * DM, DFF, DM, (bf16_t*)(wl + WL_FFA_OUT), nullptr, 0, scr, r, lane); continue; } r -= I_FO;
-        if (r < I_FO) { transpose_item(p.in[I_WFFB_OUT] + (size_t)l * DFF * DM, DFF, DM, (bf16_t*)(wl + WL_FFB_OUT), nullptr, 0, scr, r, lane); continue; } r -= I_FO;
-        if (r < I_IN) { transpose_item(p.in[I_WIN] + (size_t)l * DM * NIN, DM, NIN, (bf16_t*)(wl + WL_IN), p.in[I_NMIX] + l * DM, 0, scr, r, lane); continue; } r -= I_IN;
-        if (r < I_O) { transpose_item(p.in[I_WOUT] + (size_t)l * DM * DM, DM, DM, (bf16_t*)(wl + WL_OUT), nullptr, 0, scr, r, lane); continue; } r -= I_O;
-        if (r < I_PG) { transpose_item(p.in[I_WPEG] + (size_t)l * DM * DM, DM, DM, (bf16_t*)(wl + WL_PEG), p.in[I_NPE] + l * DM, 0, scr, r, lane); continue; } r -= I_PG;
-        transpose_item(p.in[I_WPEU] + (size_t)l * PED * DM, PED, DM, (bf16_t*)(wl + WL_PEU), nullptr, 0, scr, r, lane);
-    }
-    for (int t = gt; t < NLAYER * 4 * 128 * 16; t += NGT) {
-        const int ko = t & 15, n = (t >> 4) & 127, g = (t >> 11) & 3, l = t >> 13;
-        const float* src = p.in[I_WPOOL] + ((size_t)(l * 4 + g) * 128 + 8 * ko) * 128 + n; const float sc = p.in[I_PSCALE][l * 512 + g * 128 + n];
-        u32x4 o; o.x = pk2(src[0] * sc, src[128] * sc); o.y = pk2(src[256] * sc, src[384] * sc); o.z = pk2(src[512] * sc, src[640] * sc); o.w = pk2(src[768] * sc, src[896] * sc);
-        *(u32x4*)((bf16_t*)(ws + WS_W + (size_t)l * WL_STRIDE + WL_POOL) + ((size_t)g * 128 + n) * 128 + 8 * ko) = o;
-    }
-    bf16_t* xb = (bf16_t*)(ws + WS_XB); float* ssq = (float*)(ws + WS_SSQ);
-    for (int m0 = 4 * gw; m0 < MT; m0 += 4 * NGW) {
-        const float* xr = (m0 < MP) ? p.in[I_XP] + (size_t)m0 * DM : p.in[I_XS] + (size_t)(m0 - MP) * DM;
-        f32x4 v[4][4];
-#pragma unroll
-        for (int r = 0; r < 4; ++r)
-#pragma unroll
-            for (int j = 0; j < 4; ++j) v[r][j] = *((const f32x4*)(xr + (size_t)r * DM) + lane + 64 * j);
-#pragma unroll
-        for (int r = 0; r < 4; ++r) {
-            float sq = 0.f;
-#pragma unroll
-            for (int j = 0; j < 4; ++j) sq += (v[r][j][0] * v[r][j][0] + v[r][j][1] * v[r][j][1]) + (v[r][j][2] * v[r][j][2] + v[r][j][3] * v[r][j][3]);
-            sq = wave_sum(sq);
-#pragma unroll
-            for (int j = 0; j < 4; ++j) { u32x2 o; o.x = pk2(v[r][j][0], v[r][j][1]); o.y = pk2(v[r][j][2], v[r][j][3]); *((u32x2*)(xb + (size_t)(m0 + r) * DM) + lane + 64 * j) = o; }
-            if (lane == 0) ssq[m0 + r] = sq;
-        }
-    }
-    for (int t = gt; t < 8 * MT / 4; t += NGT) *((f32x4*)(ssq + MT) + t) = (f32x4){0.f, 0.f, 0.f, 0.f};
-    bf16_t* pb = (bf16_t*)(ws + WS_PB);
-    for (int t0 = gt; t0 < NLAYER * MT * 32; t0 += 4 * NGT) {
-        f32x4 a[4], b[4]; size_t dsto[4];
-#pragma unroll
-        for (int u = 0; u < 4; ++u) {
-            const int t = min(t0 + u * NGT, NLAYER * MT * 32 - 1);
-            const int o8 = t & 31, m = (t >> 5) % MT, l = (t >> 5) / MT;
-            const float* src = ((m < MP) ? p.in[I_PP] + ((size_t)l * MP + m) * PED : p.in[I_PS] + ((size_t)l * MS + (m - MP)) * PED) + 8 * o8;
-            a[u] = *(const f32x4*)src; b[u] = *(const f32x4*)(src + 4); dsto[u] = ((size_t)l * MT + m) * PED + 8 * o8;
-        }
-#pragma unroll
-        for (int u = 0; u < 4; ++u) { u32x4 o; o.x = pk2(a[u][0], a[u][1]); o.y = pk2(a[u][2], a[u][3]); o.z = pk2(b[u][0], b[u][1]); o.w = pk2(b[u][2], b[u][3]); *(u32x4*)(pb + dsto[u]) = o; }
-    }
-    float* rope = (float*)(ws + WS_ROPE);
-    for (int t = gt; t < 2112 * 8; t += NGT) {
-        const int i = t & 7, idx = t >> 3, pos = idx < 2048 ? idx : 4096 + idx - 2048;
-        const float ang = (float)pos * rope_inv(i); float c, s; sincos_d(ang, c, s);
-        rope[idx * 16 + i] = c; rope[idx * 16 + 8 + i] = s;
+    unsigned char* ws = PWS; unsigned char* wl = ws + WS_W + (size_t)l * WL_STRIDE;
+#define PREP_CONV(bit, SRC, Kd, Nd, DST, GK, MODE) if (mask & (bit)) { for (int it = gw; it < ((Kd) / 64) * ((Nd) / 64); it += NGW) transpose_item((SRC), (Kd), (Nd), (bf16_t*)(wl + (DST)), (GK), (MODE), scr, it, lane); }
+    PREP_CONV(PM_FFA_IN, PIN(I_WFFA_IN) + (size_t)l * DM * NFF2, DM, NFF2, WL_FFA_IN, PIN(I_NFFA) + l * DM, 1)
+    PREP_CONV(PM_FFA_OUT, PIN(I_WFFA_OUT) + (size_t)l * DFF * DM, DFF, DM, WL_FFA_OUT, nullptr, 0)
+    PREP_CONV(PM_WIN, PIN(I_WIN) + (size_t)l * DM * NIN, DM, NIN, WL_IN, PIN(I_NMIX) + l * DM, 0)
+    PREP_CONV(PM_WOUT, PIN(I_WOUT) + (size_t)l * DM * DM, DM, DM, WL_OUT, nullptr, 0)
+    PREP_CONV(PM_FFB_IN, PIN(I_WFFB_IN) + (size_t)l * DM * NFF2, DM, NFF2, WL_FFB_IN, PIN(I_NFFB) + l * DM, 1)
+    PREP_CONV(PM_FFB_OUT, PIN(I_WFFB_OUT) + (size_t)l * DFF * DM, DFF, DM, WL_FFB_OUT, nullptr, 0)
+    PREP_CONV(PM_PEG, PIN(I_WPEG) + (size_t)l * DM * DM, DM, DM, WL_PEG, PIN(I_NPE) + l * DM, 0)
+    PREP_CONV(PM_PEU, PIN(I_WPEU) + (size_t)l * PED * DM, PED, DM, WL_PEU, nullptr, 0)
+#undef PREP_CONV
+    if (mask & PM_POOL) {
+        for (int t = gt; t < 4 * 128 * 16; t += NGT) {
+            const int ko = t & 15, n = (t >> 4) & 127, g = (t >> 11) & 3;
+            const float* src = PIN(I_WPOOL) + ((size_t)(l * 4 + g) * 128 + 8 * ko) * 128 + n; const float sc = PIN(I_PSCALE)[l * 512 + g * 128 + n];
+            u32x4 o; o.x = pk2(src[0] * sc, src[128] * sc); o.y = pk2(src[256] * sc, src[384] * sc); o.z = pk2(src[512] * sc, src[640] * sc); o.w = pk2(src[768] * sc, src[896] * sc);
+            *(u32x4*)((bf16_t*)(wl + WL_POOL) + ((size_t)g * 128 + n) * 128 + 8 * ko) = o;
+        }
+    }
+    if (mask & PM_P) {
+        bf16_t* pb = (bf16_t*)(ws + WS_PB) + (size_t)l * MT * PED;
+        for (int t0 = gt; t0 < MT * 32; t0 += 4 * NGT) {
+            f32x4 a[4], b[4]; size_t dsto[4];
+#pragma unroll
+            for (int u = 0; u < 4; ++u) {
+                const int t = min(t0 + u * NGT, MT * 32 - 1);
+                const int o8 = t & 31, m = t >> 5;
+                const float* src = ((m < MP) ? PIN(I_PP) + ((size_t)l * MP + m) * PED : PIN(I_PS) + ((size_t)l * MS + (m - MP)) * PED) + 8 * o8;
+                a[u] = *(const f32x4*)src; b[u] = *(const f32x4*)(src + 4); dsto[u] = (size_t)m * PED + 8 * o8;
+            }
+#pragma unroll
+            for (int u = 0; u < 4; ++u) { u32x4 o; o.x = pk2(a[u][0], a[u][1]); o.y = pk2(a[u][2], a[u][3]); o.z = pk2(b[u][0], b[u][1]); o.w = pk2(b[u][2], b[u][3]); *(u32x4*)(pb + dsto[u]) = o; }
+        }
+    }
+    if (mask & PM_ROPE) {
+        float* rope = (float*)(ws + WS_ROPE);
+        for (int t = gt; t < 2112 * 8; t += NGT) {
+            const int i = t & 7, idx = t >> 3, pos = idx < 2048 ? idx : 4096 + idx - 2048;
+            const float ang = (float)pos * rope_inv(i); float c, s; sincos_d(ang, c, s);
+            rope[idx * 16 + i] = c; rope[idx * 16 + 8 + i] = s;
+        }
+    }
+    if (mask & PM_X) {
+        bf16_t* xb = (bf16_t*)(ws + WS_XB); float* ssq = (float*)(ws + WS_SSQ);
+        for (int m0 = 4 * gw; m0 < MT; m0 += 4 * NGW) {
+            const float* xr = (m0 < MP) ? PIN(I_XP) + (size_t)m0 * DM : PIN(I_XS) + (size_t)(m0 - MP) * DM;
+            f32x4 v[4][4];
+#pragma unroll
+            for (int r = 0; r < 4; ++r)
+#pragma unroll
+                for (int j = 0; j < 4; ++j) v[r][j] = *((const f32x4*)(xr + (size_t)r * DM) + lane + 64 * j);
+#pragma unroll
+            for (int r = 0; r < 4; ++r) {
+                float sq = 0.f;
+#pragma unroll
+                for (int j = 0; j < 4; ++j) sq += (v[r][j][0] * v[r][j][0] + v[r][j][1] * v[r][j][1]) + (v[r][j][2] * v[r][j][2] + v[r][j][3] * v[r][j][3]);
+                sq = wave_sum(sq);
+#pragma unroll
+                for (int j = 0; j < 4; ++j) { u32x2 o; o.x = pk2(v[r][j][0], v[r][j][1]); o.y = pk2(v[r][j][2], v[r][j][3]); *((u32x2*)(xb + (size_t)(m0 + r) * DM) + lane + 64 * j) = o; }
+                if (lane == 0) ssq[m0 + r] = sq;
+            }
+        }
+        for (int t = gt; t < 8 * MT / 4; t += NGT) *((f32x4*)(ssq + MT) + t) = (f32x4){0.f, 0.f, 0.f, 0.f};
     }
 }
 
@@ -372,7 +391,7 @@
 
 template <int W> __device__ __forceinline__ void pool_stage(const Params& p, const bf16_t* z, int layer, bool is_s, int b, int c, int tok0, int g, int half, int lane, LAS unsigned char* L) {
     const int oct = lane & 15, tq = lane >> 4, c0 = 128 * g + 8 * oct, t0 = 32 * half + 8 * tq;
-    const float* sp = p.in[I_SP] + ((size_t)layer * NB + b) * 15 * 512 + c0;
+    const float* sp = PIN(I_SP) + ((size_t)layer * NB + b) * 15 * 512 + c0;
     u32x4 raw[W + 7];
 #pragma unroll
     for (int j = 0; j < W + 7; ++j) {
@@ -396,7 +415,7 @@
 #pragma unroll
         for (int i = 0; i < 8; ++i) { sum[i] += u[i]; d[i] = sum[i] * rc - u[i]; sum[i] -= ul[i]; }
         *(LAS bf16x8*)(L + (t * DROW + c0) * 2) = pack8(d);
-        if (t >= 49 && (is_s || c == 31)) { float* o = p.out + (is_s ? O_US : O_UP) + (((size_t)layer * NB + b) * 15 + (t - 49)) * 512 + c0;
+        if (t >= 49 && (is_s || c == 31)) { float* o = POUT + (is_s ? O_US : O_UP) + (((size_t)layer * NB + b) * 15 + (t - 49)) * 512 + c0;
             *(f32x4*)o = (f32x4){u[0], u[1], u[2], u[3]}; *(f32x4*)(o + 4) = (f32x4){u[4], u[5], u[6], u[7]}; }
     }
 }
@@ -409,8 +428,8 @@
     const int tok0 = is_s ? MP + b * 64 : b * SEQ + c * 64;
     const int kstart = is_s ? 0 : (c >= 2 ? 0 : (2 - c) * 64);
     const int pidx0 = is_s ? 2048 : c * 64;
-    const bf16_t* z = (const bf16_t*)(p.ws + WS_Z); bf16_t* mix = (bf16_t*)(p.ws + WS_MIX);
-    const float* rope = (const float*)(p.ws + WS_ROPE);
+    const bf16_t* z = (const bf16_t*)(PWS + WS_Z); bf16_t* mix = (bf16_t*)(PWS + WS_MIX);
+    const float* rope = (const float*)(PWS + WS_ROPE);
     const int q16 = lane & 15, quad = lane >> 4, h = wave, kvhq = h >> 2;
     const int piece = tid & 31, rsub = tid >> 5, sub = piece & 7, kvh = (piece >> 3) & 1; const bool isK = piece < 16;
     const int klo = is_s ? 128 : kstart, npass = (192 - klo) >> 4;
@@ -421,17 +440,17 @@
 #pragma unroll 1
         for (int ps = 0; ps < 8; ++ps) {
             const int kk = 16 * ps + rsub; const size_t o = ((((size_t)layer * NB + b) * 128 + kk) * 2 + kvh) * 64 + sub * 8;
-            const float* src = (isK ? p.in[I_CK] : p.in[I_CV]) + o;
+            const float* src = (isK ? PIN(I_CK) : PIN(I_CV)) + o;
             const f32x4 a0 = *(const f32x4*)src, a1 = *(const f32x4*)(src + 4);
             float v[8] = {a0[0], a0[1], a0[2], a0[3], a1[0], a1[1], a1[2], a1[3]};
             *(LAS bf16x8*)(L + (isK ? LK_OFF : LV_OFF) + ((kvh * 192 + kk) * KROW + sub * 8) * 2) = pack8(v);
-            if (kk >= 64) { float* dst = p.out + (isK ? O_KS : O_VS) + ((((size_t)layer * NB + b) * 128 + (kk - 64)) * 2 + kvh) * 64 + sub * 8; *(f32x4*)dst = a0; *(f32x4*)(dst + 4) = a1; }
+            if (kk >= 64) { float* dst = POUT + (isK ? O_KS : O_VS) + ((((size_t)layer * NB + b) * 128 + (kk - 64)) * 2 + kvh) * 64 + sub * 8; *(f32x4*)dst = a0; *(f32x4*)(dst + 4) = a1; }
         }
     }
     {
         float kn[8];
 #pragma unroll
-        for (int i = 0; i < 8; ++i) kn[i] = p.in[I_KN][layer * 64 + sub * 8 + i];
+        for (int i = 0; i < 8; ++i) kn[i] = PIN(I_KN)[layer * 64 + sub * 8 + i];
 #pragma unroll
         for (int ps = 0; ps < 12; ++ps) if (ps < npass) {
             const int kk = klo + 16 * ps + rsub;
@@ -454,7 +473,7 @@
             int orow = -1;
             if (is_s) orow = kk - 64; else if (c >= 30 && kk >= 128) orow = (c - 30) * 64 + (kk - 128);
             if (orow >= 0) {
-                float* dst = p.out + (isK ? (is_s ? O_KS : O_KP) : (is_s ? O_VS : O_VP)) + ((((size_t)layer * NB + b) * 128 + orow) * 2 + kvh) * 64 + sub * 8;
+                float* dst = POUT + (isK ? (is_s ? O_KS : O_KP) : (is_s ? O_VS : O_VP)) + ((((size_t)layer * NB + b) * 128 + orow) * 2 + kvh) * 64 + sub * 8;
                 *(f32x4*)dst = (f32x4){v[0], v[1], v[2], v[3]}; *(f32x4*)(dst + 4) = (f32x4){v[4], v[5], v[6], v[7]};
             }
         }
@@ -465,7 +484,7 @@
     {
         float gq0[8], gq1[8];
 #pragma unroll
-        for (int i = 0; i < 8; ++i) { gq0[i] = p.in[I_QN][layer * 64 + 8 * quad + i]; gq1[i] = p.in[I_QN][layer * 64 + 32 + 8 * quad + i]; }
+        for (int i = 0; i < 8; ++i) { gq0[i] = PIN(I_QN)[layer * 64 + 8 * quad + i]; gq1[i] = PIN(I_QN)[layer * 64 + 32 + 8 * quad + i]; }
         constexpr float QS = 0.125f * LOG2E;
 #pragma unroll
         for (int qb = 0; qb < 4; ++qb) {
@@ -491,7 +510,7 @@
     }
     __syncthreads();
     {
-        const float sinkv = p.in[I_SINK][layer * 8 + h] * LOG2E;
+        const float sinkv = PIN(I_SINK)[layer * 8 + h] * LOG2E;
         const LAS unsigned char* Kb = L + LK_OFF + ((kvhq * 192 + q16) * KROW + 8 * quad) * 2;
         const LAS unsigned char* Vb = L + LV_OFF + ((kvhq * 192 + 4 * quad + (q16 >> 2)) * KROW + 4 * (q16 & 3)) * 2;
 #pragma unroll
@@ -565,7 +584,7 @@
         for (int tb = 0; tb < 2; ++tb)
 #pragma unroll
             for (int ks = 0; ks < 4; ++ks) dfr[tb][ks] = *(const LAS bf16x8*)(L + ((32 * th + 16 * tb + q16) * DROW + 128 * g + 32 * ks + 8 * quad) * 2);
-        const bf16_t* wp = (const bf16_t*)(p.ws + WS_W + (size_t)layer * WL_STRIDE + WL_POOL) + (size_t)g * 128 * 128;
+        const bf16_t* wp = (const bf16_t*)(PWS + WS_W + (size_t)layer * WL_STRIDE + WL_POOL) + (size_t)g * 128 * 128;
 #pragma unroll 2
         for (int nt = 0; nt < 8; ++nt) {
             bf16x8 wf[4];
@@ -658,15 +677,18 @@
     LAS unsigned char* L = (LAS unsigned char*)lds_raw;
     cg::grid_group grid = cg::this_grid();
     const int wv = __builtin_amdgcn_readfirstlane((int)threadIdx.x >> 6);
-#define PHASE_VARS size_t oz_ = 0; int ly = layer; asm volatile("" : "+s"(oz_), "+s"(ly)); unsigned char* ws = p.ws + oz_; bf16_t* xb = (bf16_t*)(ws + WS_XB); bf16_t* act = (bf16_t*)(ws + WS_ACT); bf16_t* zb = (bf16_t*)(ws + WS_Z); bf16_t* mixb = (bf16_t*)(ws + WS_MIX); bf16_t* ub = (bf16_t*)(ws + WS_U); \
-        float* xres = p.out + O_Y; unsigned char* wl = ws + WS_W + (size_t)ly * WL_STRIDE; float* sq = (float*)(ws + WS_SSQ) + (size_t)ly * 4 * MT; (void)xb; (void)act; (void)zb; (void)mixb; (void)ub; (void)xres; (void)wl; (void)sq;
+    if (threadIdx.x < 26) *(LAS unsigned long long*)(L + 131072 + 256 + 8 * threadIdx.x) = threadIdx.x < 24 ? (unsigned long long)p.in[threadIdx.x] : threadIdx.x == 24 ? (unsigned long long)p.ws : (unsigned long long)p.out;
+#define PHASE_VARS size_t oz_ = 0; int ly = layer; asm volatile("" : "+s"(oz_), "+s"(ly)); unsigned char* ws = PWS + oz_; bf16_t* xb = (bf16_t*)(ws + WS_XB); bf16_t* act = (bf16_t*)(ws + WS_ACT); bf16_t* zb = (bf16_t*)(ws + WS_Z); bf16_t* mixb = (bf16_t*)(ws + WS_MIX); bf16_t* ub = (bf16_t*)(ws + WS_U); \
+        float* xres = POUT + O_Y; unsigned char* wl = ws + WS_W + (size_t)ly * WL_STRIDE; float* sq = (float*)(ws + WS_SSQ) + (size_t)ly * 4 * MT; (void)xb; (void)act; (void)zb; (void)mixb; (void)ub; (void)xres; (void)wl; (void)sq;
     const int G = gridDim.x, c = blockIdx.x;
-#define XBAR() do { XcdBarrier bar_; bar_.bar = (unsigned*)(p.ws + WS_BAR); bar_.x = xb_xcc_id(); bar_.st = (volatile LAS unsigned*)(L + 131072 + 64); int t_ = tid_of(wv); asm volatile("" : "+v"(t_)); xcd_barrier(bar_, t_ == 0); } while (0)
+#define TAIL_PREP(first_idle, lyr, msk) do { int Gt_ = G, ct_ = c, lt_ = (lyr); asm volatile("" : "+s"(Gt_), "+s"(ct_), "+s"(lt_)); if (Gt_ == 256 && ct_ >= (first_idle) && lt_ < NLAYER) prep(p, L, wv, ct_ - (first_idle), 256 - (first_idle), lt_, (msk)); } while (0)
+#define XBAR() do { XcdBarrier bar_; bar_.bar = (unsigned*)(PWS + WS_BAR); bar_.x = xb_xcc_id(); bar_.st = (volatile LAS unsigned*)(L + 131072 + 64); int t_ = tid_of(wv); asm volatile("" : "+v"(t_)); xcd_barrier(bar_, t_ == 0); } while (0)
     volatile LAS unsigned* bst = (volatile LAS unsigned*)(L + 131072 + 64);
     if (threadIdx.x == 0) { bst[0] = 0u; bst[1] = 0u; }
     __syncthreads();
-    (void)xcd_barrier_post((unsigned*)(p.ws + WS_BAR), bst);
-    prologue(p, L, wv);
+    (void)xcd_barrier_post((unsigned*)(PWS + WS_BAR), bst);
+    if (G == 256) prep(p, L, wv, c, G, 0, PM_X | PM_FFA_IN | PM_FFA_OUT);
+    else { prep(p, L, wv, c, G, 0, PM_X | PM_ROPE | PM_ALLW); prep(p, L, wv, c, G, 1, PM_ALLW); }
     grid.sync();
 #pragma unroll 1
     for (int layer = 0; layer < NLAYER; ++layer) {
@@ -676,16 +698,20 @@
         { PHASE_VARS pg8::Gemm g{act, (const bf16_t*)(wl + WL_FFA_OUT), MT, DM, DFF}; pg8::StaticOrder S; S.init(MT, DM, G, c);
           EpiResid<0> E{ly == 0 ? xb : (const bf16_t*)(ws + WS_XB2), xb, nullptr, sq + MT, 0.5f, nullptr, nullptr};
           pg8::gemm_phase<EpiResid<0>, pg8::StaticOrder, true, true>(L, g, S, E, wv); }
+        TAIL_PREP(32, layer == 0 ? 0 : NLAYER, PM_WIN | PM_POOL | PM_ROPE | PM_WOUT | PM_FFB_IN | PM_FFB_OUT | PM_PEG | PM_PEU | PM_P);
         XBAR();
         { PHASE_VARS pg8::Gemm g{xb, (const bf16_t*)(wl + WL_IN), MT, NIN, DM}; pg8::StaticOrder S; S.init(MT, NIN, G, c); EpiStore E{zb, NIN, sq + MT};
           pg8::gemm_phase<EpiStore, pg8::StaticOrder, true, true>(L, g, S, E, wv); }
+        TAIL_PREP(40, layer + 1, PM_FFA_IN);
         XBAR();
 #pragma unroll 1
         for (int cu = c; cu < 1056; cu += G) { int Gl = G; asm volatile("" : "+s"(Gl)); const int un = (Gl == 256 && cu < 1024) ? ((cu & 255) << 2) + (cu >> 8) : cu; mixer_unit(p, layer, un, L, wv); }
+        TAIL_PREP(32, layer + 1, PM_FFA_OUT | PM_WIN | PM_POOL | PM_P);
         XBAR();
         { PHASE_VARS pg8::Gemm g{mixb, (const bf16_t*)(wl + WL_OUT), MT, DM, DM}; pg8::StaticOrder S; S.init(MT, DM, G, c);
           EpiResid<0> E{xb, xb, nullptr, sq + 2 * MT, 1.0f, nullptr, nullptr};
           pg8::gemm_phase<EpiResid<0>, pg8::StaticOrder, true, true>(L, g, S, E, wv); }
+        TAIL_PREP(32, layer + 1, PM_FFB_IN);
         XBAR();
         { PHASE_VARS pg8::Gemm g{xb, (const bf16_t*)(wl + WL_FFB_IN), MT, NFF2, DM}; pg8::StaticOrder S; S.init(MT, NFF2, G, c); EpiSwiglu E{act, sq + 2 * MT};
           pg8::gemm_phase<EpiSwiglu, pg8::StaticOrder, true, true>(L, g, S, E, wv); }
@@ -702,6 +728,7 @@
         { PHASE_VARS pg8::Gemm g{xb, (const bf16_t*)(wl + WL_PEG), MT, DM, DM}; pg8::StaticOrder S; S.init(MT, DM, G, c);
           EpiResid<1> E{xb, (bf16_t*)(ws + WS_XB2), ly + 1 < NLAYER ? nullptr : xres, sq + 4 * MT, 1.0f, (const bf16_t*)(ws + WS_U2), sq + 3 * MT};
           pg8::gemm_phase<EpiResid<1>, pg8::StaticOrder, true, true>(L, g, S, E, wv); }
+        TAIL_PREP(32, layer + 1, PM_FFB_OUT | PM_WOUT | PM_PEG | PM_PEU);
         if (layer + 1 < NLAYER) XBAR();
     }
 }
```

After: 6.347 ms. No clear change (-0.7%).
